# Kernel optimization log

Hardware: AMD Instinct MI355X
Metric: run time of the kernel (lower is better)

The kernel has to match this reference:

```python
"""Hybrid conditioned decoder block: parallel MLA + sliding-window GQA (with sinks and T5 bias) merged by per-channel sigmoid gates, then a squared-ReLU MLP, adaLN-modulated, causal.

Inputs:
  x          (BATCH, SEQ, D_MODEL) float32   residual stream
  c          (BATCH, D_MODEL) float32        per-sequence conditioning vector
  positions  (BATCH, SEQ) int32              absolute token positions (contiguous, per-sequence offset)
Output:
  (BATCH, SEQ, D_MODEL)
"""
import math
import jax, jax.numpy as jnp
from jax import lax

D_MODEL = 1024
BATCH = 4
SEQ = 4096
DEPTH = 1

MLA_HEADS = 8
MLA_Q_RANK = 256
MLA_KV_RANK = 128
MLA_NOPE = 64
MLA_ROPE = 32
MLA_V = 64
SWA_Q_HEADS = 16
SWA_KV_HEADS = 2
SWA_HEAD = 64
WINDOW = 128
BLOCK = 128
REL_BUCKETS = 32
REL_MAX_DIST = 128
D_FF = 4 * D_MODEL
ROPE_THETA = 10000.0
EPS = 1e-6

IN_SIZES = (MLA_Q_RANK, MLA_KV_RANK, MLA_ROPE,
            SWA_Q_HEADS * SWA_HEAD, SWA_KV_HEADS * SWA_HEAD, SWA_KV_HEADS * SWA_HEAD,
            D_MODEL, D_MODEL)
D_IN = sum(IN_SIZES)


def rmsnorm(x, g):
    xf = x.astype(jnp.float32)
    y = xf * lax.rsqrt(jnp.mean(xf * xf, axis=-1, keepdims=True) + EPS)
    return (y * g.astype(jnp.float32)).astype(x.dtype)


def modulate(h, shift, scale):
    return h * (1 + scale[:, None, :]) + shift[:, None, :]


def apply_rope(t, pos):
    half = t.shape[-1] // 2
    inv = ROPE_THETA ** (-jnp.arange(half, dtype=jnp.float32) / half)
    ang = pos.astype(jnp.float32)[..., None] * inv
    cos = jnp.cos(ang)[:, :, None, :]
    sin = jnp.sin(ang)[:, :, None, :]
    t1 = t[..., :half].astype(jnp.float32)
    t2 = t[..., half:].astype(jnp.float32)
    return jnp.concatenate([t1 * cos - t2 * sin, t1 * sin + t2 * cos], axis=-1).astype(t.dtype)


def rel_bucket(rel):
    n = jnp.maximum(rel, 0)
    max_exact = REL_BUCKETS // 2
    nf = jnp.maximum(n, 1).astype(jnp.float32)
    large = max_exact + (jnp.log(nf / max_exact) / math.log(REL_MAX_DIST / max_exact)
                         * (REL_BUCKETS - max_exact)).astype(jnp.int32)
    large = jnp.minimum(large, REL_BUCKETS - 1)
    return jnp.where(n < max_exact, n, large)


def mla_attention(q_lat, kv_lat, k_rope_raw, pos, g_q, g_kv, w_uq, w_ukv):
    B, S, _ = q_lat.shape
    q = jnp.einsum('bsr,rhd->bshd', rmsnorm(q_lat, g_q), w_uq)
    q_nope = q[..., :MLA_NOPE]
    q_pe = apply_rope(q[..., MLA_NOPE:], pos)
    kv = jnp.einsum('bsr,rhd->bshd', rmsnorm(kv_lat, g_kv), w_ukv)
    k_nope = kv[..., :MLA_NOPE]
    v = kv[..., MLA_NOPE:]
    k_pe = apply_rope(k_rope_raw[:, :, None, :], pos)[:, :, 0, :]
    scale = (MLA_NOPE + MLA_ROPE) ** -0.5
    nblk = S // BLOCK
    qn = q_nope.reshape(B, nblk, BLOCK, MLA_HEADS, MLA_NOPE).transpose(1, 0, 2, 3, 4)
    qp = q_pe.reshape(B, nblk, BLOCK, MLA_HEADS, MLA_ROPE).transpose(1, 0, 2, 3, 4)
    k_idx = jnp.arange(S)

    def one_block(args):
        i, qn_i, qp_i = args
        s = (jnp.einsum('bqhd,bkhd->bhqk', qn_i, k_nope)
             + jnp.einsum('bqhd,bkd->bhqk', qp_i, k_pe)).astype(jnp.float32) * scale
        q_idx = i * BLOCK + jnp.arange(BLOCK)
        mask = k_idx[None, :] <= q_idx[:, None]
        s = jnp.where(mask[None, None], s, -jnp.inf)
        p = jax.nn.softmax(s, axis=-1).astype(v.dtype)
        return jnp.einsum('bhqk,bkhd->bqhd', p, v)

    out = lax.map(one_block, (jnp.arange(nblk), qn, qp))
    return out.transpose(1, 0, 2, 3, 4).reshape(B, S, MLA_HEADS * MLA_V)


def swa_attention(q, k, v, pos, sinks, rel_bias):
    B, S = q.shape[0], q.shape[1]
    nblk = S // BLOCK
    G = SWA_Q_HEADS // SWA_KV_HEADS
    qb = q.reshape(B, nblk, BLOCK, SWA_KV_HEADS, G, SWA_HEAD)

    def band(t):
        tb = t.reshape((B, nblk, BLOCK) + t.shape[2:])
        pad = [(0, 0), (1, 0)] + [(0, 0)] * (tb.ndim - 2)
        prev = jnp.pad(tb, pad)[:, :-1]
        return jnp.concatenate([prev, tb], axis=2)

    kb, vb = band(k), band(v)
    s = jnp.einsum('bnqhgd,bnkhd->bnhgqk', qb, kb).astype(jnp.float32) * (SWA_HEAD ** -0.5)
    pq = pos.reshape(B, nblk, BLOCK)
    pk = band(pos)
    bucket = rel_bucket(pq[..., :, None] - pk[..., None, :])
    bias = rel_bias[:, bucket]
    bias = bias.reshape((SWA_KV_HEADS, G) + bias.shape[1:]).transpose(2, 3, 0, 1, 4, 5)
    s = s + bias.astype(jnp.float32)
    a = jnp.arange(BLOCK)[:, None]
    b = jnp.arange(2 * BLOCK)[None, :]
    dist = BLOCK + a - b
    band_ok = (dist >= 0) & (dist < WINDOW)
    blk = jnp.arange(nblk)[:, None, None]
    k_ok = (blk * BLOCK - BLOCK + b[None]) >= 0
    mask = band_ok[None] & k_ok
    s = jnp.where(mask[None, :, None, None], s, -jnp.inf)
    sink = jnp.broadcast_to(
        sinks.reshape(SWA_KV_HEADS, G)[None, None, :, :, None, None].astype(jnp.float32),
        s.shape[:-1] + (1,))
    p = jax.nn.softmax(jnp.concatenate([s, sink], axis=-1), axis=-1)[..., :-1]
    out = jnp.einsum('bnhgqk,bnkhd->bnqhgd', p.astype(vb.dtype), vb)
    return out.reshape(B, S, SWA_Q_HEADS * SWA_HEAD)


def setup_inputs(seed: int = 0) -> dict:
    key = jax.random.key(seed)
    ks = jax.random.split(key, 24)
    f32 = jnp.float32
    nrm = lambda k, shape, s: jax.random.normal(k, shape, f32) * s
    x = jax.random.normal(ks[0], (BATCH, SEQ, D_MODEL), f32)
    c = jax.random.normal(ks[1], (BATCH, D_MODEL), f32)
    start = jax.random.randint(ks[2], (BATCH, 1), 0, 1024, dtype=jnp.int32)
    positions = start + jnp.arange(SEQ, dtype=jnp.int32)[None, :]
    return {
        "x": x,
        "c": c,
        "positions": positions,
        "rel_bias": nrm(ks[3], (SWA_Q_HEADS, REL_BUCKETS), 0.5),
        "ada_w": nrm(ks[4], (DEPTH, D_MODEL, 6 * D_MODEL), 0.5 * D_MODEL ** -0.5),
        "ada_b": nrm(ks[5], (DEPTH, 6 * D_MODEL), 0.02),
        "ln_mix_g": 1.0 + nrm(ks[6], (DEPTH, D_MODEL), 0.01),
        "w_in": nrm(ks[7], (DEPTH, D_MODEL, D_IN), D_MODEL ** -0.5),
        "b_gate": nrm(ks[8], (DEPTH, 2 * D_MODEL), 0.02),
        "mla_q_norm_g": 1.0 + nrm(ks[9], (DEPTH, MLA_Q_RANK), 0.01),
        "mla_kv_norm_g": 1.0 + nrm(ks[10], (DEPTH, MLA_KV_RANK), 0.01),
        "w_uq": nrm(ks[11], (DEPTH, MLA_Q_RANK, MLA_HEADS, MLA_NOPE + MLA_ROPE), MLA_Q_RANK ** -0.5),
        "w_ukv": nrm(ks[12], (DEPTH, MLA_KV_RANK, MLA_HEADS, MLA_NOPE + MLA_V), MLA_KV_RANK ** -0.5),
        "swa_sinks": nrm(ks[13], (DEPTH, SWA_Q_HEADS), 0.5),
        "w_o_mla": nrm(ks[14], (DEPTH, MLA_HEADS * MLA_V, D_MODEL), (MLA_HEADS * MLA_V) ** -0.5),
        "w_o_swa": nrm(ks[15], (DEPTH, SWA_Q_HEADS * SWA_HEAD, D_MODEL), (SWA_Q_HEADS * SWA_HEAD) ** -0.5),
        "w_o": nrm(ks[16], (DEPTH, D_MODEL, D_MODEL), D_MODEL ** -0.5),
        "ln_mlp_g": 1.0 + nrm(ks[17], (DEPTH, D_MODEL), 0.01),
        "w_ff1": nrm(ks[18], (DEPTH, D_MODEL, D_FF), D_MODEL ** -0.5),
        "w_ff2": nrm(ks[19], (DEPTH, D_FF, D_MODEL), D_FF ** -0.5),
        "ln_final_g": 1.0 + nrm(ks[20], (D_MODEL,), 0.01),
    }


def reference(x, c, positions, rel_bias, ada_w, ada_b, ln_mix_g, w_in, b_gate,
              mla_q_norm_g, mla_kv_norm_g, w_uq, w_ukv, swa_sinks, w_o_mla, w_o_swa, w_o,
              ln_mlp_g, w_ff1, w_ff2, ln_final_g):
    B, S, D = x.shape
    HQ, HKV = SWA_Q_HEADS, SWA_KV_HEADS
    bounds = []
    acc = 0
    for sz in IN_SIZES[:-1]:
        acc += sz
        bounds.append(acc)
    for l in range(DEPTH):
        mod = jax.nn.silu(c) @ ada_w[l] + ada_b[l]
        sh1, sc1, ga1, sh2, sc2, ga2 = jnp.split(mod, 6, axis=-1)

        h = modulate(rmsnorm(x, ln_mix_g[l]), sh1, sc1)
        proj = h @ w_in[l]
        q_lat, kv_lat, k_rope, q_s, k_s, v_s, gl_a, gl_b = jnp.split(proj, bounds, axis=-1)

        y_mla = mla_attention(q_lat, kv_lat, k_rope, positions,
                              mla_q_norm_g[l], mla_kv_norm_g[l], w_uq[l], w_ukv[l])
        y_swa = swa_attention(q_s.reshape(B, S, HQ, SWA_HEAD),
                              k_s.reshape(B, S, HKV, SWA_HEAD),
                              v_s.reshape(B, S, HKV, SWA_HEAD),
                              positions, swa_sinks[l], rel_bias)
        g_a = jax.nn.sigmoid(gl_a + b_gate[l, :D])
        g_b = jax.nn.sigmoid(gl_b + b_gate[l, D:])
        merged = g_a * (y_mla @ w_o_mla[l]) + g_b * (y_swa @ w_o_swa[l])
        x = x + ga1[:, None, :] * (merged @ w_o[l])

        h = modulate(rmsnorm(x, ln_mlp_g[l]), sh2, sc2)
        u = jnp.square(jax.nn.relu(h @ w_ff1[l]))
        x = x + ga2[:, None, :] * (u @ w_ff2[l])
    return rmsnorm(x, ln_final_g)
```

## Files before the change

kernel.hip:

```cpp
#include <hip/hip_runtime.h>
#include <cstdio>
#include <cstdint>

#define GAS __attribute__((address_space(1)))
#define LAS __attribute__((address_space(3)))
typedef unsigned short bf16_t;
typedef short bf16x8 __attribute__((ext_vector_type(8)));
typedef short s16x4 __attribute__((ext_vector_type(4)));
typedef float f32x4 __attribute__((ext_vector_type(4)));
typedef float f32x16 __attribute__((ext_vector_type(16)));
typedef unsigned u32x4 __attribute__((ext_vector_type(4)));
typedef unsigned u32x2 __attribute__((ext_vector_type(2)));

constexpr int NB = 4, SEQ = 4096, DM = 1024, M = NB * SEQ, DFF = 4096;
constexpr int NIN = 3840;
constexpr float EPS = 1e-6f;
constexpr float LOG2E = 1.4426950408889634f;
constexpr float C2M = 0.10206207261596575f * LOG2E;
constexpr float C2S = 0.125f * LOG2E;

constexpr size_t MiB = 1u << 20;
constexpr size_t WS_CTL = 0, CTL_ZERO_BYTES = 1 * MiB;
constexpr size_t CTL_SSQ_Q = 256 * 1024, CTL_SSQ_KV = 320 * 1024, CTL_SSQ1 = 384 * 1024, CTL_SSQ2 = 448 * 1024;
constexpr size_t WS_WIN = 1 * MiB;
constexpr size_t WS_WUQ = WS_WIN + (size_t)NIN * 1024 * 2;
constexpr size_t WS_WUKV = WS_WUQ + 768 * 256 * 2;
constexpr size_t WS_WOMLA = WS_WUKV + 1024 * 128 * 2;
constexpr size_t WS_WOSWA = WS_WOMLA + 1024 * 512 * 2;
constexpr size_t WS_WO = WS_WOSWA + 1024 * 1024 * 2;
constexpr size_t WS_W1 = WS_WO + 1024 * 1024 * 2;
constexpr size_t WS_W2 = WS_W1 + (size_t)4096 * 1024 * 2;
constexpr size_t WS_MOD = WS_W2 + (size_t)4096 * 1024 * 2;
constexpr size_t WS_BIAS2 = WS_MOD + 4 * 6144 * 4;
constexpr size_t WS_TB = WS_BIAS2 + 4 * 4096 * 4;
constexpr size_t WS_SMALL_END = WS_TB + 16 * 132 * 4;
static_assert(WS_SMALL_END <= 32 * MiB, "small region");
constexpr size_t WS_QN = 32 * MiB, WS_QP = 48 * MiB, WS_KN = 56 * MiB, WS_VM = 72 * MiB, WS_CS = 88 * MiB, WS_SN = 89 * MiB;
constexpr size_t WS_X1B = 64 * MiB;
constexpr size_t WS_A2 = 32 * MiB;
constexpr size_t WS_QS = 96 * MiB, WS_GA = 128 * MiB, WS_GB = 160 * MiB, WS_QLAT = 192 * MiB, WS_KVLAT = 200 * MiB, WS_KPE = 204 * MiB, WS_KS = 205 * MiB, WS_VS = 209 * MiB;
constexpr size_t WS_U = 96 * MiB;
constexpr size_t WS_H = 224 * MiB, WS_MERGED = 224 * MiB;
constexpr size_t WS_END = 256 * MiB;
constexpr int CW_BAR = 4096, CW_FLAG = 64; constexpr unsigned CTL_READY = 0x5EED600Du;

constexpr int RING_BYTES = 131072, LDSCTL_OFF = RING_BYTES, MISC_OFF = LDSCTL_OFF + 320, LDS_BYTES = 147456;
constexpr int NWAVES = 8;

__device__ __forceinline__ unsigned f2bf(float f) { unsigned u = __builtin_bit_cast(unsigned, f); return (u + 0x7fffu + ((u >> 16) & 1u)) >> 16; }
__device__ __forceinline__ unsigned pk2(float lo, float hi) { return f2bf(lo) | (f2bf(hi) << 16); }
typedef float f32x2_t __attribute__((ext_vector_type(2))); typedef __bf16 bf16x2_t __attribute__((ext_vector_type(2)));
__device__ __forceinline__ unsigned cvt_pk_bf16(float lo, float hi) { f32x2_t v = {lo, hi}; bf16x2_t b = __builtin_convertvector(v, bf16x2_t); return __builtin_bit_cast(unsigned, b); }
__device__ __forceinline__ float bf2f(unsigned short b) { return __builtin_bit_cast(float, (unsigned)b << 16); }
__device__ __forceinline__ u32x2 pack4(f32x4 v) { u32x2 w; w.x = cvt_pk_bf16(v[0], v[1]); w.y = cvt_pk_bf16(v[2], v[3]); return w; }
__device__ __forceinline__ f32x4 unpack4(u32x2 w) { f32x4 v; v[0] = __builtin_bit_cast(float, w.x << 16); v[1] = __builtin_bit_cast(float, w.x & 0xffff0000u); v[2] = __builtin_bit_cast(float, w.y << 16); v[3] = __builtin_bit_cast(float, w.y & 0xffff0000u); return v; }

namespace pg8 {
constexpr int BM = 256, BK = 64, HALF = 128, HTB = HALF * BK * 2, STAGE_BYTES = 8 * HTB, NXCD = 8, WGM = 8;
__host__ __device__ __forceinline__ int lds_byte(int r, int c) { const int st = (r >> 4) * 2 + (c >> 5), rr = r & 15, cc = c & 31, ob = rr * 64 + cc * 2; return st * 1024 + (ob ^ (((ob >> 9) & 1) << 5)); }
__host__ __device__ __forceinline__ void stage_rc(int b, int& R, int& C) { const int st = b / 1024, sb = b % 1024, swz = sb ^ (((sb >> 9) & 1) << 5); R = (st >> 1) * 16 + swz / 64; C = (st & 1) * 32 + (swz % 64) / 2; }
__host__ __device__ __forceinline__ int perm32(int rho) { const int n = rho >> 4, i = rho & 15; return 8 * (i >> 2) + 4 * n + (i & 3); }
struct Unit { int pm, pn; };
__host__ __device__ __forceinline__ int pair_qb(int slot) { const int q = 4 * (slot >> 3) + ((slot & 7) >> 1); return (slot & 1) ? 15 - q : q; }
struct Gemm { const bf16_t* A; const bf16_t* Bt; int M, N, K; const bf16_t* A2; const bf16_t* Bt2; int K2; };
struct StaticOrder {
    int nM, nN, nwg, G, c; bool pp;
    __host__ __device__ void init(int M_, int N_, int G_, int c_, bool pp_ = false) { nM = M_ / BM; nN = N_ / BM; nwg = nM * nN; G = G_; c = c_; pp = pp_; }
    __host__ __device__ bool next(int i, Unit& u) const {
        const long L = (long)i * G + c; if (L >= nwg) return false;
        int wgid = (int)L; { const int q = nwg / NXCD, r = nwg % NXCD, xcd = wgid % NXCD, off = wgid / NXCD; wgid = (xcd < r ? xcd * (q + 1) : r * (q + 1) + (xcd - r) * q) + off; }
        const int nig = WGM * nN, gid = wgid / nig, fm = gid * WGM, gsz = (nM - fm) < WGM ? (nM - fm) : WGM;
        u.pm = fm + ((wgid % nig) % gsz); u.pn = (wgid % nig) / gsz;
        if (pp) u.pm = (u.pm & ~15) | pair_qb(u.pm & 15);
        return true;
    }
};
struct NoTail { template <class... A> __device__ __forceinline__ void operator()(A&&...) const {} };
template <class Epi, bool ALIGN_EPI, class Tail = NoTail, bool TWO = false, int TILED = 0>
__device__ __forceinline__ void gemm_phase(LAS unsigned char* lds, const Gemm g, const StaticOrder& S, const Epi& E, const Tail& T = Tail()) {
    int tid = threadIdx.x; asm volatile("" : "+v"(tid));
    const int wid = __builtin_amdgcn_readfirstlane(tid >> 6), lane = tid & 63, wr = wid >> 2, wc = wid & 3, fr = lane & 15, fq = lane >> 4;
    const int K = g.K, K2 = TWO ? g.K2 : 0, nt1 = K / BK, nt = nt1 + K2 / BK;
    unsigned voffA[2], voffB[2], voffA2[2], voffB2[2];
    constexpr bool TA = (TILED & 1) != 0, TB = (TILED & 2) != 0;
#pragma unroll
    for (int i = 0; i < 2; ++i) { int R, C; stage_rc(tid * 16 + i * 8192, R, C); const int Rb = (R & ~31) + perm32(R & 31);
        voffA[i] = (unsigned)(R * (TA ? BK : K) + C) * 2u; voffB[i] = (unsigned)(Rb * (TB ? BK : K) + C) * 2u;
        voffA2[i] = (unsigned)(R * (TA ? BK : K2) + C) * 2u; voffB2[i] = (unsigned)(Rb * (TB ? BK : K2) + C) * 2u; }
    const size_t kstepA = TA ? (size_t)BM * BK * 2 : (size_t)(BK * 2), kstepB = TB ? (size_t)BM * BK * 2 : (size_t)(BK * 2);
    const size_t hstepA = TA ? (size_t)HALF * BK * 2 : (size_t)HALF * K * 2, hstepA2 = TA ? (size_t)HALF * BK * 2 : (size_t)HALF * K2 * 2;
    const size_t hstepB = TB ? (size_t)HALF * BK * 2 : (size_t)HALF * K * 2, hstepB2 = TB ? (size_t)HALF * BK * 2 : (size_t)HALF * K2 * 2;
    const size_t tstepA = TA ? (size_t)nt1 * BM * BK * 2 : 2 * hstepA, tstepA2 = TA ? (size_t)(nt - nt1) * BM * BK * 2 : 2 * hstepA2;
    const size_t tstepB = TB ? (size_t)nt1 * BM * BK * 2 : 2 * hstepB, tstepB2 = TB ? (size_t)(nt - nt1) * BM * BK * 2 : 2 * hstepB2;
    const unsigned ldsw = (unsigned)wid * 1024u;
    const int aoff = lds_byte(wr * 64 + fr, fq * 8), boff = lds_byte(wc * 32 + fr, fq * 8);
#define PG8_SA(b, h) (((b) * 2 + (h)) * HTB)
#define PG8_SB(b, h) ((4 + (b) * 2 + (h)) * HTB)
#define PG8_STAGE(bufoff, gbase, voff) do { _Pragma("unroll") for (int _i = 0; _i < 2; ++_i) \
        __builtin_amdgcn_global_load_lds((const unsigned*)((const char*)(gbase) + (voff)[_i]), (LAS unsigned*)(lds + (bufoff) + ldsw + _i * 8192), 16, 0, 0); } while (0)
#define PG8_LDA(dst, b, h) do { _Pragma("unroll") for (int m = 0; m < 4; ++m) _Pragma("unroll") for (int k = 0; k < 2; ++k) dst[m][k] = *(const LAS bf16x8*)(lds + PG8_SA(b, h) + aoff + m * 2048 + k * 1024); } while (0)
#define PG8_LDB(dst, b, h) do { _Pragma("unroll") for (int n = 0; n < 2; ++n) _Pragma("unroll") for (int k = 0; k < 2; ++k) dst[n][k] = *(const LAS bf16x8*)(lds + PG8_SB(b, h) + boff + n * 2048 + k * 1024); } while (0)
#define PG8_MMA(ai, bj, At, Bt) do { __builtin_amdgcn_s_setprio(1); _Pragma("unroll") for (int m = 0; m < 4; ++m) _Pragma("unroll") for (int n = 0; n < 2; ++n) _Pragma("unroll") for (int k = 0; k < 2; ++k) \
        acc[ai][bj][m][n] = __builtin_amdgcn_mfma_f32_16x16x32_bf16(Bt[n][k], At[m][k], acc[ai][bj][m][n], 0, 0, 0); __builtin_amdgcn_s_setprio(0); } while (0)
#define PG8_WAIT_V(n) asm volatile("s_waitcnt vmcnt(" #n ")" ::: "memory")
#define PG8_WAIT_L(n) asm volatile("s_waitcnt lgkmcnt(" #n ")" ::: "memory")
#define PG8_BAR __builtin_amdgcn_s_barrier()
#define PG8_SCHED __builtin_amdgcn_sched_barrier(0)
    Unit cur, nxt; int ui = 0;
    if (!S.next(0, cur)) return;
    f32x4 acc[2][2][4][2];
#pragma unroll
    for (int a = 0; a < 2; ++a)
#pragma unroll
        for (int b = 0; b < 2; ++b)
#pragma unroll
            for (int m = 0; m < 4; ++m)
#pragma unroll
                for (int n = 0; n < 2; ++n) acc[a][b][m][n] = (f32x4){0.f, 0.f, 0.f, 0.f};
    bf16x8 At[4][2], B0[2][2], B1[2][2];
    const char* cA = (const char*)g.A + (size_t)cur.pm * tstepA; const char* cB = (const char*)g.Bt + (size_t)cur.pn * tstepB;
    const char* cA2 = TWO ? (const char*)g.A2 + (size_t)cur.pm * tstepA2 : nullptr; const char* cB2 = TWO ? (const char*)g.Bt2 + (size_t)cur.pn * tstepB2 : nullptr;
    PG8_STAGE(PG8_SB(0, 0), cB, voffB); PG8_STAGE(PG8_SB(0, 1), cB + hstepB, voffB); PG8_STAGE(PG8_SA(0, 0), cA, voffA); PG8_STAGE(PG8_SA(0, 1), cA + hstepA, voffA);
    if (wr == 1) PG8_BAR;
    PG8_WAIT_V(2); PG8_BAR;
    PG8_STAGE(PG8_SB(1, 0), cB + kstepB, voffB); PG8_STAGE(PG8_SA(1, 0), cA + kstepA, voffA); PG8_STAGE(PG8_SB(1, 1), cB + hstepB + kstepB, voffB);
    PG8_WAIT_V(6); PG8_BAR;
    for (;;) {
        const bool has_next = S.next(ui + 1, nxt);
        const char* nA = has_next ? (const char*)g.A + (size_t)nxt.pm * tstepA : cA; const char* nB = has_next ? (const char*)g.Bt + (size_t)nxt.pn * tstepB : cB;
        for (int t = 0; t < nt; t += 2) {
            const bool last = (t == nt - 2);
            if constexpr (TWO) { if (t == nt1) E.mid(acc, cur, wr, wc, fr, fq); }
            const bool s1 = !TWO || (t + 1 < nt1), s2 = !TWO || last || (t + 2 < nt1);
            const char* a1 = s1 ? cA + (size_t)(t + 1) * kstepA : cA2 + (size_t)(t + 1 - nt1) * kstepA; const size_t h1 = s1 ? hstepA : hstepA2; const unsigned vA1[2] = {s1 ? voffA[0] : voffA2[0], s1 ? voffA[1] : voffA2[1]};
            const char* a2 = last ? nA : (s2 ? cA + (size_t)(t + 2) * kstepA : cA2 + (size_t)(t + 2 - nt1) * kstepA);
            const char* b2 = last ? nB : (s2 ? cB + (size_t)(t + 2) * kstepB : cB2 + (size_t)(t + 2 - nt1) * kstepB);
            const size_t h2 = s2 ? hstepA : hstepA2, hb2 = s2 ? hstepB : hstepB2; const unsigned vA2[2] = {s2 ? voffA[0] : voffA2[0], s2 ? voffA[1] : voffA2[1]}, vB2[2] = {s2 ? voffB[0] : voffB2[0], s2 ? voffB[1] : voffB2[1]};
            const char* a3 = a2 + kstepA; const char* b3 = b2 + kstepB;
            PG8_LDB(B0, 0, 0); PG8_LDB(B1, 0, 1); PG8_SCHED; PG8_LDA(At, 0, 0); PG8_STAGE(PG8_SA(1, 1), a1 + h1, vA1);
            PG8_WAIT_V(8); PG8_WAIT_L(0); PG8_BAR; PG8_MMA(0, 0, At, B0); PG8_MMA(0, 1, At, B1); PG8_BAR; PG8_SCHED;
            PG8_LDA(At, 0, 1); PG8_STAGE(PG8_SB(0, 0), b2, vB2); PG8_STAGE(PG8_SB(0, 1), b2 + hb2, vB2); PG8_STAGE(PG8_SA(0, 0), a2, vA2);
            PG8_WAIT_V(8); PG8_WAIT_L(0); PG8_BAR; PG8_MMA(1, 0, At, B0); PG8_MMA(1, 1, At, B1); PG8_BAR; PG8_SCHED;
            PG8_LDB(B0, 1, 0); PG8_LDB(B1, 1, 1); PG8_SCHED; PG8_LDA(At, 1, 0); PG8_STAGE(PG8_SA(0, 1), a2 + h2, vA2);
            PG8_WAIT_V(8); PG8_WAIT_L(0); PG8_BAR; PG8_MMA(0, 0, At, B0); PG8_MMA(0, 1, At, B1); PG8_BAR; PG8_SCHED;
            PG8_LDA(At, 1, 1); PG8_STAGE(PG8_SB(1, 0), b3, vB2); PG8_STAGE(PG8_SB(1, 1), b3 + hb2, vB2); PG8_STAGE(PG8_SA(1, 0), a3, vA2);
            PG8_WAIT_V(8); PG8_WAIT_L(0); PG8_BAR; PG8_MMA(1, 0, At, B0); PG8_MMA(1, 1, At, B1); PG8_BAR; PG8_SCHED;
        }
        if constexpr (ALIGN_EPI) { if (wr == 0) PG8_BAR; }
        E(acc, cur, wr, wc, fr, fq);
        if (!has_next) break;
#pragma unroll
        for (int a = 0; a < 2; ++a)
#pragma unroll
            for (int b = 0; b < 2; ++b)
#pragma unroll
                for (int m = 0; m < 4; ++m)
#pragma unroll
                    for (int n = 0; n < 2; ++n) acc[a][b][m][n] = (f32x4){0.f, 0.f, 0.f, 0.f};
        cur = nxt; cA = nA; cB = nB; ++ui;
        if constexpr (TWO) { cA2 = (const char*)g.A2 + (size_t)cur.pm * tstepA2; cB2 = (const char*)g.Bt2 + (size_t)cur.pn * tstepB2; }
        if constexpr (ALIGN_EPI) { if (wr == 1) PG8_BAR; }
    }
    PG8_WAIT_V(0);
    if constexpr (!ALIGN_EPI) { if (wr == 0) PG8_BAR; }
    PG8_BAR;
    T(acc, cur, wr, wc, fr, fq);
#undef PG8_SA
#undef PG8_SB
#undef PG8_STAGE
#undef PG8_LDA
#undef PG8_LDB
#undef PG8_MMA
#undef PG8_WAIT_V
#undef PG8_WAIT_L
#undef PG8_BAR
#undef PG8_SCHED
}
}

#define EPI_ARGS f32x4 (&acc)[2][2][4][2], const pg8::Unit& u, int wr, int wc, int fr, int fq
#define FOR_AI_M _Pragma("unroll") for (int ai = 0; ai < 2; ++ai) _Pragma("unroll") for (int m = 0; m < 4; ++m)
#define FOR_BJ_N _Pragma("unroll") for (int bj = 0; bj < 2; ++bj) _Pragma("unroll") for (int n = 0; n < 2; ++n)
__device__ __forceinline__ float quad_sum(float s) { s += __shfl_xor(s, 16); s += __shfl_xor(s, 32); return s; }
__device__ __forceinline__ float ld_agent(const float* p) { return __hip_atomic_load(p, __ATOMIC_RELAXED, __HIP_MEMORY_SCOPE_AGENT); }
__device__ __forceinline__ float sigmoidf(float v) { return __builtin_amdgcn_rcpf(1.f + __expf(-v)); }

__device__ __forceinline__ u32x4 pack8(f32x4 a, f32x4 b) { u32x4 w; w.x = cvt_pk_bf16(a[0], a[1]); w.y = cvt_pk_bf16(a[2], a[3]); w.z = cvt_pk_bf16(b[0], b[1]); w.w = cvt_pk_bf16(b[2], b[3]); return w; }
__device__ __forceinline__ void unpack8(u32x4 w, f32x4& a, f32x4& b) { a = unpack4((u32x2){w.x, w.y}); b = unpack4((u32x2){w.z, w.w}); }
__device__ __forceinline__ float sumsq8(f32x4 a, f32x4 b) { return ((a[0] * a[0] + a[1] * a[1]) + (a[2] * a[2] + a[3] * a[3])) + ((b[0] * b[0] + b[1] * b[1]) + (b[2] * b[2] + b[3] * b[3])); }
#define FOR_BJ _Pragma("unroll") for (int bj = 0; bj < 2; ++bj)

struct EpiP1 {
    bf16_t *QLAT, *KVLAT, *KPE, *QS, *KS, *VS, *GA, *GB; float *ssq_q, *ssq_kv; const float *cs, *sn, *bgate;
    __device__ __forceinline__ void operator()(EPI_ARGS) const {
        const int pn = u.pn, row0 = u.pm * 256 + wr * 64 + fr, cl = wc * 32 + fq * 8;
        if (pn == 0) {
            FOR_AI_M { const int row = row0 + ai * 128 + m * 16; float s = 0.f;
                FOR_BJ { s += sumsq8(acc[ai][bj][m][0], acc[ai][bj][m][1]); *(u32x4*)(QLAT + (size_t)row * 256 + bj * 128 + cl) = pack8(acc[ai][bj][m][0], acc[ai][bj][m][1]); }
                s = quad_sum(s); if (fq == 0) unsafeAtomicAdd(ssq_q + row, s); }
        } else if (pn == 1) {
            FOR_AI_M { const int row = row0 + ai * 128 + m * 16;
                float s = sumsq8(acc[ai][0][m][0], acc[ai][0][m][1]); *(u32x4*)(KVLAT + (size_t)row * 128 + cl) = pack8(acc[ai][0][m][0], acc[ai][0][m][1]);
                s = quad_sum(s); if (fq == 0) unsafeAtomicAdd(ssq_kv + row, s);
                if (wc == 0) { const f32x4 t1 = acc[ai][1][m][0], t2 = acc[ai][1][m][1]; const f32x4 c = *(const f32x4*)(cs + (size_t)row * 16 + fq * 4), sv = *(const f32x4*)(sn + (size_t)row * 16 + fq * 4);
                    *(u32x4*)(KPE + (size_t)row * 32 + fq * 8) = pack8(t1 * c - t2 * sv, t1 * sv + t2 * c); } }
        } else if (pn < 6) {
            const int cb = (pn - 2) * 256;
            FOR_AI_M { const int row = row0 + ai * 128 + m * 16;
                FOR_BJ *(u32x4*)(QS + (size_t)row * 1024 + cb + bj * 128 + cl) = pack8(acc[ai][bj][m][0] * C2S, acc[ai][bj][m][1] * C2S); }
        } else if (pn == 6) {
            FOR_AI_M { const int row = row0 + ai * 128 + m * 16;
                *(u32x4*)(KS + (size_t)row * 128 + cl) = pack8(acc[ai][0][m][0], acc[ai][0][m][1]); *(u32x4*)(VS + (size_t)row * 128 + cl) = pack8(acc[ai][1][m][0], acc[ai][1][m][1]); }
        } else {
            const int cb = (pn - 7) * 128 + cl; const float* bg = bgate + cb;
            f32x4 ba[2], bb[2];
#pragma unroll
            for (int n = 0; n < 2; ++n) { ba[n] = *(const f32x4*)(bg + n * 4); bb[n] = *(const f32x4*)(bg + 1024 + n * 4); }
            FOR_AI_M { const int row = row0 + ai * 128 + m * 16; f32x4 r[2], gb[2];
#pragma unroll
                for (int n = 0; n < 2; ++n) { const f32x4 va = acc[ai][0][m][n] + ba[n], vb = acc[ai][1][m][n] + bb[n];
#pragma unroll
                    for (int j = 0; j < 4; ++j) { const float eb1 = 1.f + fminf(__expf(-vb[j]), 1e30f); gb[n][j] = __builtin_amdgcn_rcpf(eb1); r[n][j] = eb1 * sigmoidf(va[j]); } }
                *(u32x4*)(GA + (size_t)row * 1024 + cb) = pack8(r[0], r[1]); *(u32x4*)(GB + (size_t)row * 1024 + cb) = pack8(gb[0], gb[1]); }
        }
    }
};
struct EpiQ {
    bf16_t *QN, *QP; const float *ssq_q, *cs, *sn;
    __device__ __forceinline__ void operator()(EPI_ARGS) const {
        const int pn = u.pn, row0 = u.pm * 256 + wr * 64 + fr, cl = wc * 32 + fq * 8;
        if (pn < 2) {
            FOR_AI_M { const int row = row0 + ai * 128 + m * 16; const float rs = __builtin_amdgcn_rsqf(ld_agent(ssq_q + row) * (1.f / 256.f) + EPS) * C2M;
                FOR_BJ *(u32x4*)(QN + (size_t)row * 512 + pn * 256 + bj * 128 + cl) = pack8(acc[ai][bj][m][0] * rs, acc[ai][bj][m][1] * rs); }
        } else {
            FOR_AI_M { const int row = row0 + ai * 128 + m * 16; const float rs = __builtin_amdgcn_rsqf(ld_agent(ssq_q + row) * (1.f / 256.f) + EPS) * C2M;
                const f32x4 c = *(const f32x4*)(cs + (size_t)row * 16 + fq * 4) * rs, sv = *(const f32x4*)(sn + (size_t)row * 16 + fq * 4) * rs;
                FOR_BJ { const f32x4 t1 = acc[ai][bj][m][0], t2 = acc[ai][bj][m][1];
                    *(u32x4*)(QP + (size_t)row * 256 + (bj * 4 + wc) * 32 + fq * 8) = pack8(t1 * c - t2 * sv, t1 * sv + t2 * c); }
                asm volatile("" ::: "memory"); }
        }
    }
};
struct EpiKV {
    bf16_t *KN, *VM; const float* ssq_kv;
    __device__ __forceinline__ void operator()(EPI_ARGS) const {
        const int pn = u.pn, row0 = u.pm * 256 + wr * 64 + fr, cl = wc * 32 + fq * 8; bf16_t* O = (pn < 2 ? KN : VM) + (pn & 1) * 256;
        FOR_AI_M { const int row = row0 + ai * 128 + m * 16; const float rs = __builtin_amdgcn_rsqf(ld_agent(ssq_kv + row) * (1.f / 128.f) + EPS);
            FOR_BJ *(u32x4*)(O + (size_t)row * 512 + bj * 128 + cl) = pack8(acc[ai][bj][m][0] * rs, acc[ai][bj][m][1] * rs); }
    }
};
struct EpiMerge {
    const bf16_t *GA, *GB; bf16_t* T;
    __device__ __forceinline__ void mid(EPI_ARGS) const {
        int row0 = u.pm * 256 + wr * 64 + fr; const int c0 = u.pn * 256 + wc * 32 + fq * 8;
        asm volatile("" : "+v"(row0));
        FOR_AI_M { const int row = row0 + ai * 128 + m * 16;
            FOR_BJ { const size_t off = (size_t)row * 1024 + c0 + bj * 128; f32x4 r0, r1; unpack8(*(const u32x4*)(GA + off), r0, r1);
                acc[ai][bj][m][0] *= r0; acc[ai][bj][m][1] *= r1; }
            if (m & 1) asm volatile("" ::: "memory"); }
    }
    __device__ __forceinline__ void operator()(EPI_ARGS) const {
        const int row0 = u.pm * 256 + wr * 64 + fr, c0 = u.pn * 256 + wc * 32 + fq * 8;
        FOR_AI_M { const int row = row0 + ai * 128 + m * 16;
            FOR_BJ { const size_t off = (size_t)row * 1024 + c0 + bj * 128; f32x4 g0, g1; unpack8(*(const u32x4*)(GB + off), g0, g1);
                *(u32x4*)(T + off) = pack8(g0 * acc[ai][bj][m][0], g1 * acc[ai][bj][m][1]); } }
    }
};
struct EpiX1 {
    const float* x; bf16_t* X1B; bf16_t* A2; float* ssq1; const float* mod; const float* gmlp;
    __device__ __forceinline__ void operator()(EPI_ARGS) const {
        const int row0 = u.pm * 256 + wr * 64 + fr, c0 = u.pn * 256 + wc * 32 + fq * 8; const float* mb = mod + (size_t)(u.pm >> 4) * 6144;
        f32x4 ga[2][2], gm[2][2];
        FOR_BJ_N { const int c = c0 + bj * 128 + n * 4; ga[bj][n] = *(const f32x4*)(mb + 2 * 1024 + c); gm[bj][n] = (*(const f32x4*)(mb + 4 * 1024 + c) + 1.f) * *(const f32x4*)(gmlp + c); }
        FOR_AI_M { const int row = row0 + ai * 128 + m * 16; float s = 0.f;
            FOR_BJ { const size_t off = (size_t)row * 1024 + c0 + bj * 128;
                const f32x4 v0 = __builtin_nontemporal_load((const f32x4*)(x + off)) + ga[bj][0] * acc[ai][bj][m][0], v1 = __builtin_nontemporal_load((const f32x4*)(x + off + 4)) + ga[bj][1] * acc[ai][bj][m][1];
                s += sumsq8(v0, v1); *(u32x4*)(X1B + off) = pack8(v0, v1); *(u32x4*)(A2 + ((size_t)(u.pm * 16 + u.pn * 4 + bj * 2 + (wc >> 1)) * 256 + (row & 255)) * 64 + (wc & 1) * 32 + fq * 8) = pack8(v0 * gm[bj][0], v1 * gm[bj][1]); }
            s = quad_sum(s); if (fq == 0) unsafeAtomicAdd(ssq1 + row, s); }
    }
};
struct EpiFF1 {
    bf16_t* U; const float* ssq1; const float* bias2;
    __device__ __forceinline__ void operator()(EPI_ARGS) const {
        const int row0 = u.pm * 256 + wr * 64 + fr, c0 = u.pn * 256 + wc * 32 + fq * 8; const float* bb = bias2 + (size_t)(u.pm >> 4) * 4096;
        f32x4 bv[2][2];
        FOR_BJ_N bv[bj][n] = *(const f32x4*)(bb + c0 + bj * 128 + n * 4);
        FOR_AI_M { const int row = row0 + ai * 128 + m * 16; const float rs = __builtin_amdgcn_rsqf(ld_agent(ssq1 + row) * (1.f / 1024.f) + EPS);
            FOR_BJ { f32x4 v0 = acc[ai][bj][m][0] * rs + bv[bj][0], v1 = acc[ai][bj][m][1] * rs + bv[bj][1];
                v0[0] = fmaxf(v0[0], 0.f); v0[1] = fmaxf(v0[1], 0.f); v0[2] = fmaxf(v0[2], 0.f); v0[3] = fmaxf(v0[3], 0.f); v1[0] = fmaxf(v1[0], 0.f); v1[1] = fmaxf(v1[1], 0.f); v1[2] = fmaxf(v1[2], 0.f); v1[3] = fmaxf(v1[3], 0.f);
                *(u32x4*)(U + ((size_t)(u.pm * 64 + u.pn * 4 + bj * 2 + (wc >> 1)) * 256 + (row & 255)) * 64 + (wc & 1) * 32 + fq * 8) = pack8(v0 * v0, v1 * v1); } }
    }
};
struct EpiX2 {
    const bf16_t* X1B; float* X; float* ssq2; const float* mod; bool fuse;
    __device__ __forceinline__ void operator()(EPI_ARGS) const {
        const int row0 = u.pm * 256 + wr * 64 + fr, c0 = u.pn * 256 + wc * 32 + fq * 8; const float* mb = mod + (size_t)(u.pm >> 4) * 6144;
        f32x4 ga[2][2];
        FOR_BJ_N ga[bj][n] = *(const f32x4*)(mb + 5 * 1024 + c0 + bj * 128 + n * 4);
        FOR_AI_M { const int row = row0 + ai * 128 + m * 16; float s = 0.f;
            FOR_BJ { const size_t off = (size_t)row * 1024 + c0 + bj * 128; f32x4 x0, x1v; unpack8(*(const u32x4*)(X1B + off), x0, x1v);
                const f32x4 v0 = x0 + ga[bj][0] * acc[ai][bj][m][0], v1 = x1v + ga[bj][1] * acc[ai][bj][m][1];
                s += sumsq8(v0, v1); if (fuse) { acc[ai][bj][m][0] = v0; acc[ai][bj][m][1] = v1; } else { *(f32x4*)(X + off) = v0; *(f32x4*)(X + off + 4) = v1; } }
            s = quad_sum(s); if (fq == 0) unsafeAtomicAdd(ssq2 + row, s); }
    }
};
namespace att {
constexpr int VB = 8192;
constexpr float THR = 8.f;
__device__ __forceinline__ void glds16(const void* g, LAS unsigned char* l) { unsigned keep; const unsigned dst = (unsigned)__builtin_amdgcn_readfirstlane((int)(unsigned)(uintptr_t)l);
    asm volatile("s_mov_b32 %0, m0\n\ts_mov_b32 m0, %2\n\ts_nop 0\n\tglobal_load_lds_dwordx4 %1, off\n\ts_mov_b32 m0, %0" : "=&s"(keep) : "v"(g), "s"(dst) : "memory"); }
__device__ __forceinline__ s16x4 vtr(const LAS unsigned char* p) { return __builtin_bit_cast(s16x4, __builtin_amdgcn_ds_read_tr16_b64_v4i16((LAS s16x4*)p)); }
__device__ __forceinline__ float max3(float a, float b, float c) { return fmaxf(fmaxf(a, b), c); }
#define ATT_WAITBAR_N(n) do { if ((n) == 0) ATT_WAITBAR(0); else if ((n) == 1) ATT_WAITBAR(1); else if ((n) == 2) ATT_WAITBAR(2); else ATT_WAITBAR(3); } while (0)
#define ATT_WAITBAR(N) do { asm volatile("s_waitcnt vmcnt(" #N ") lgkmcnt(0)" ::: "memory"); __builtin_amdgcn_s_barrier(); asm volatile("" ::: "memory"); } while (0)
struct State { float m; f32x16 negm, lacc, o[2]; };
#define SBAR() __builtin_amdgcn_sched_barrier(0)
#define K_RD(i) asm volatile("ds_read_b128 %0, %1 offset:%c2" : "=v"(kf[i]) : "v"(kaddr), "i"(((i) >> 1) * 2048 + ((i) & 1) * 512) : "memory")
#define V_RD(i) asm volatile("ds_read_b64_tr_b16 %0, %1 offset:%c2" : "=v"(vf[i]) : "v"(vaddr), "i"(((((i) >> 1) & 3) * 1024) + (((i) & 1) * 512)) : "memory")
template <int NKS> __device__ __forceinline__ void k_issue(bf16x8* kf, unsigned kaddr) {
    K_RD(0); K_RD(1); K_RD(2); K_RD(3); K_RD(4); K_RD(5); K_RD(6); K_RD(7);
    if constexpr (NKS == 6) { K_RD(8); K_RD(9); K_RD(10); K_RD(11); }
}
template <int NKS> __device__ __forceinline__ void k_fence(bf16x8* kf) {
    if constexpr (NKS == 6) asm volatile("" : "+v"(kf[0]), "+v"(kf[1]), "+v"(kf[2]), "+v"(kf[3]), "+v"(kf[4]), "+v"(kf[5]), "+v"(kf[6]), "+v"(kf[7]), "+v"(kf[8]), "+v"(kf[9]), "+v"(kf[10]), "+v"(kf[11]));
    else asm volatile("" : "+v"(kf[0]), "+v"(kf[1]), "+v"(kf[2]), "+v"(kf[3]), "+v"(kf[4]), "+v"(kf[5]), "+v"(kf[6]), "+v"(kf[7]));
}
__device__ __forceinline__ void v_issue(s16x4* vf, unsigned vaddr) {
    V_RD(0); V_RD(1); V_RD(2); V_RD(3); V_RD(4); V_RD(5); V_RD(6); V_RD(7);
}
__device__ __forceinline__ void v_wait(s16x4* vf) {
    asm volatile("s_waitcnt lgkmcnt(0)" : "+v"(vf[0]), "+v"(vf[1]), "+v"(vf[2]), "+v"(vf[3]), "+v"(vf[4]), "+v"(vf[5]), "+v"(vf[6]), "+v"(vf[7]));
}
__device__ __forceinline__ void v_wait8(s16x4* vf) {
    asm volatile("s_waitcnt lgkmcnt(8)" : "+v"(vf[0]), "+v"(vf[1]), "+v"(vf[2]), "+v"(vf[3]), "+v"(vf[4]), "+v"(vf[5]), "+v"(vf[6]), "+v"(vf[7]));
}
__device__ __forceinline__ void k_wait8_4(bf16x8* kf) {
    asm volatile("s_waitcnt lgkmcnt(8)" : "+v"(kf[0]), "+v"(kf[1]), "+v"(kf[2]), "+v"(kf[3]), "+v"(kf[4]), "+v"(kf[5]), "+v"(kf[6]), "+v"(kf[7]));
}
template <int NKS> __device__ __forceinline__ void k_wait(bf16x8* kf) {
    if constexpr (NKS == 6) asm volatile("s_waitcnt lgkmcnt(0)" : "+v"(kf[0]), "+v"(kf[1]), "+v"(kf[2]), "+v"(kf[3]), "+v"(kf[4]), "+v"(kf[5]), "+v"(kf[6]), "+v"(kf[7]), "+v"(kf[8]), "+v"(kf[9]), "+v"(kf[10]), "+v"(kf[11]));
    else asm volatile("s_waitcnt lgkmcnt(0)" : "+v"(kf[0]), "+v"(kf[1]), "+v"(kf[2]), "+v"(kf[3]), "+v"(kf[4]), "+v"(kf[5]), "+v"(kf[6]), "+v"(kf[7]));
}
template <int NKS> __device__ __forceinline__ void qk_mma(f32x16& p0, f32x16& p1, const bf16x8* kf, const bf16x8* qr, const f32x16& negm) {
#pragma unroll
    for (int ks = 0; ks < NKS; ++ks) {
        if (ks == 0) { p0 = __builtin_amdgcn_mfma_f32_32x32x16_bf16(kf[0], qr[0], negm, 0, 0, 0); p1 = __builtin_amdgcn_mfma_f32_32x32x16_bf16(kf[1], qr[0], negm, 0, 0, 0); }
        else { p0 = __builtin_amdgcn_mfma_f32_32x32x16_bf16(kf[2 * ks], qr[ks], p0, 0, 0, 0); p1 = __builtin_amdgcn_mfma_f32_32x32x16_bf16(kf[2 * ks + 1], qr[ks], p1, 0, 0, 0); }
    }
}
__device__ __forceinline__ void decide(f32x16& c0, f32x16& c1, bool first, State& st) {
    float a = max3(c0[0], c0[1], c1[0]), b = max3(c0[2], c0[3], c1[1]); a = max3(a, c1[2], c1[3]);
#pragma unroll
    for (int r = 4; r < 16; r += 4) { a = max3(a, c0[r], c0[r + 1]); b = max3(b, c0[r + 2], c0[r + 3]); a = max3(a, c1[r], c1[r + 1]); b = max3(b, c1[r + 2], c1[r + 3]); }
    float mx = fmaxf(a, b);
    { auto rr = __builtin_amdgcn_permlane32_swap(__float_as_uint(mx), __float_as_uint(mx), false, false); mx = fmaxf(__uint_as_float(rr[0]), __uint_as_float(rr[1])); }
    if (first || __any(mx > THR)) {
        const float dl = first ? mx : fmaxf(mx, 0.f), f = __builtin_amdgcn_exp2f(-dl);
        st.m += dl;
#pragma unroll
        for (int r = 0; r < 16; ++r) { c0[r] -= dl; c1[r] -= dl; st.negm[r] = -st.m; st.o[0][r] *= f; st.o[1][r] *= f; st.lacc[r] *= f; }
    }
}
__device__ __forceinline__ void exp_pack(f32x16& p0, f32x16& p1, bf16x8* pa) {
#pragma unroll
    for (int r = 0; r < 16; ++r) { p0[r] = __builtin_amdgcn_exp2f(p0[r]); p1[r] = __builtin_amdgcn_exp2f(p1[r]); }
    u32x4 w0 = {cvt_pk_bf16(p0[0], p0[1]), cvt_pk_bf16(p0[2], p0[3]), cvt_pk_bf16(p0[4], p0[5]), cvt_pk_bf16(p0[6], p0[7])};
    u32x4 w1 = {cvt_pk_bf16(p0[8], p0[9]), cvt_pk_bf16(p0[10], p0[11]), cvt_pk_bf16(p0[12], p0[13]), cvt_pk_bf16(p0[14], p0[15])};
    u32x4 w2 = {cvt_pk_bf16(p1[0], p1[1]), cvt_pk_bf16(p1[2], p1[3]), cvt_pk_bf16(p1[4], p1[5]), cvt_pk_bf16(p1[6], p1[7])};
    u32x4 w3 = {cvt_pk_bf16(p1[8], p1[9]), cvt_pk_bf16(p1[10], p1[11]), cvt_pk_bf16(p1[12], p1[13]), cvt_pk_bf16(p1[14], p1[15])};
    pa[0] = __builtin_bit_cast(bf16x8, w0); pa[1] = __builtin_bit_cast(bf16x8, w1); pa[2] = __builtin_bit_cast(bf16x8, w2); pa[3] = __builtin_bit_cast(bf16x8, w3);
}
template <bool LSUM> __device__ __forceinline__ void pv_mma(f32x16& o, f32x16& lacc, const s16x4* vf, const bf16x8* pa) {
    const u32x4 onew = {0x3f803f80u, 0x3f803f80u, 0x3f803f80u, 0x3f803f80u}; const bf16x8 ones = __builtin_bit_cast(bf16x8, onew);
#pragma unroll
    for (int ks = 0; ks < 4; ++ks) {
        if (LSUM) lacc = __builtin_amdgcn_mfma_f32_32x32x16_bf16(ones, pa[ks], lacc, 0, 0, 0);
        const s16x4 lo = vf[ks * 2], hh = vf[ks * 2 + 1];
        const bf16x8 v = {lo[0], lo[1], lo[2], lo[3], hh[0], hh[1], hh[2], hh[3]};
        o = __builtin_amdgcn_mfma_f32_32x32x16_bf16(v, pa[ks], o, 0, 0, 0);
    }
}
__device__ __forceinline__ void store_o(bf16_t* orow, const f32x16* o, float inv, int hi) {
#pragma unroll
    for (int d0 = 0; d0 < 2; ++d0)
#pragma unroll
        for (int g = 0; g < 4; ++g) { f32x4 v = {o[d0][4 * g], o[d0][4 * g + 1], o[d0][4 * g + 2], o[d0][4 * g + 3]}; *(u32x2*)(orow + d0 * 32 + 8 * g + 4 * hi) = pack4(v * inv); }
}

constexpr int MLA_KB = 12288, MLA_NK = 4, MLA_NV = 4, MLA_V0 = MLA_NK * MLA_KB, MLA_LDS = MLA_V0 + MLA_NV * VB;
__device__ __forceinline__ void mla_mask(f32x16& p0, f32x16& p1, int t, int qrow, int hi) {
    const int kb = 64 * t + 4 * hi;
#pragma unroll
    for (int r = 0; r < 16; ++r) { const int kv = kb + (r & 3) + 8 * (r >> 2); if (kv > qrow) p0[r] = -INFINITY; if (kv + 32 > qrow) p1[r] = -INFINITY; }
}
struct St2 { float m, l; f32x16 o[2], negm; };
__device__ __forceinline__ bf16x8 ldv2(const LAS unsigned char* p) { const s16x4 lo = vtr(p), hh = vtr(p + 512); return (bf16x8){lo[0], lo[1], lo[2], lo[3], hh[0], hh[1], hh[2], hh[3]}; }
template <bool DO_PV, bool DO_QK>
__device__ __forceinline__ float mla_iter(f32x16& s0, f32x16& s1, f32x16& n0, f32x16& n1, const bf16x8* pin, bf16x8* pout, St2& st, const bf16x8* qr,
                                          const LAS unsigned char* kslot, const LAS unsigned char* vslot, bool MASK, bool first, bool grpB, int nis, int t, int qrow, int r32, int hi, int lane) {
    const LAS unsigned char* vp = vslot + ((lane >> 4) & 1) * 32 + (lane & 3) * 8 + (4 * hi + ((lane & 15) >> 2)) * 64;
    const LAS unsigned char* kb = kslot + hi * 1024 + r32 * 16;
    if (MASK) mla_mask(s0, s1, t, qrow, hi);
#define LDV(ks, d0) (DO_PV ? ldv2(vp + (d0) * 4096 + (ks) * 1024) : (bf16x8){0, 0, 0, 0, 0, 0, 0, 0})
#define LDK(ks, hf) (DO_QK ? *(const LAS bf16x8*)(kb + (ks) * 2048 + (hf) * 512) : (bf16x8){0, 0, 0, 0, 0, 0, 0, 0})
    const bf16x8 fr0 = LDV(0, 0);
    const bf16x8 fr1 = LDV(0, 1);
    const bf16x8 fr2 = LDV(1, 0);
    const bf16x8 fr3 = LDV(1, 1);
    if (DO_PV) st.o[0] = __builtin_amdgcn_mfma_f32_32x32x16_bf16(fr0, pin[0], st.o[0], 0, 0, 0);
    float a = max3(s0[0], s0[1], s1[0]), b = max3(s0[2], s0[3], s1[1]);
    a = max3(a, s1[2], s1[3]);
    a = max3(a, s0[4], s0[5]); b = max3(b, s0[6], s0[7]);
    a = max3(a, s1[4], s1[5]); b = max3(b, s1[6], s1[7]);
    asm volatile("" : "+v"(a), "+v"(b));
    SBAR();
    const bf16x8 fr4 = LDV(2, 0);
    if (DO_PV) st.o[1] = __builtin_amdgcn_mfma_f32_32x32x16_bf16(fr1, pin[0], st.o[1], 0, 0, 0);
    a = max3(a, s0[8], s0[9]); b = max3(b, s0[10], s0[11]);
    a = max3(a, s1[8], s1[9]); b = max3(b, s1[10], s1[11]);
    a = max3(a, s0[12], s0[13]); b = max3(b, s0[14], s0[15]);
    a = max3(a, s1[12], s1[13]); b = max3(b, s1[14], s1[15]);
    asm volatile("" : "+v"(a), "+v"(b));
    SBAR();
    const bf16x8 fr5 = LDV(2, 1);
    if (DO_PV) st.o[0] = __builtin_amdgcn_mfma_f32_32x32x16_bf16(fr2, pin[1], st.o[0], 0, 0, 0);
    float mx = fmaxf(a, b);
    { auto rr = __builtin_amdgcn_permlane32_swap(__float_as_uint(mx), __float_as_uint(mx), false, false); mx = fmaxf(__uint_as_float(rr[0]), __uint_as_float(rr[1])); }
    asm volatile("" : "+v"(mx));
    SBAR();
    const bf16x8 fr6 = LDV(3, 0);
    if (DO_PV) st.o[1] = __builtin_amdgcn_mfma_f32_32x32x16_bf16(fr3, pin[1], st.o[1], 0, 0, 0);
    float f = 1.f;
    if (first || __any(mx > THR)) {
        const float dl = (first || mx > THR) ? mx : 0.f; f = __builtin_amdgcn_exp2f(-dl); st.m += dl;
        _Pragma("unroll") for (int r = 0; r < 16; ++r) { s0[r] -= dl; s1[r] -= dl; st.negm[r] = -st.m; }
    }
    float sum = 0.f;
    u32x4 w0 = {0u, 0u, 0u, 0u}, w1 = w0, w2 = w0, w3 = w0;
    SBAR();
    const bf16x8 fr7 = LDV(3, 1);
    if (DO_PV) st.o[0] = __builtin_amdgcn_mfma_f32_32x32x16_bf16(fr4, pin[2], st.o[0], 0, 0, 0);
    s0[0] = __builtin_amdgcn_exp2f(s0[0]); sum += s0[0];
    s0[1] = __builtin_amdgcn_exp2f(s0[1]); sum += s0[1];
    asm volatile("" : "+v"(sum));
    SBAR();
    const bf16x8 fr8 = LDK(0, 0);
    if (DO_PV) st.o[1] = __builtin_amdgcn_mfma_f32_32x32x16_bf16(fr5, pin[2], st.o[1], 0, 0, 0);
    s0[2] = __builtin_amdgcn_exp2f(s0[2]); sum += s0[2];
    s0[3] = __builtin_amdgcn_exp2f(s0[3]); sum += s0[3];
    w0[0] = cvt_pk_bf16(s0[0], s0[1]);
    asm volatile("" : "+v"(sum), "+v"(w0));
    SBAR();
    const bf16x8 fr9 = LDK(0, 1);
    if (DO_PV) st.o[0] = __builtin_amdgcn_mfma_f32_32x32x16_bf16(fr6, pin[3], st.o[0], 0, 0, 0);
    s0[4] = __builtin_amdgcn_exp2f(s0[4]); sum += s0[4];
    s0[5] = __builtin_amdgcn_exp2f(s0[5]); sum += s0[5];
    w0[1] = cvt_pk_bf16(s0[2], s0[3]);
    asm volatile("" : "+v"(sum), "+v"(w0));
    SBAR();
    const bf16x8 fr10 = LDK(1, 0);
    if (DO_PV) st.o[1] = __builtin_amdgcn_mfma_f32_32x32x16_bf16(fr7, pin[3], st.o[1], 0, 0, 0);
    s0[6] = __builtin_amdgcn_exp2f(s0[6]); sum += s0[6];
    s0[7] = __builtin_amdgcn_exp2f(s0[7]); sum += s0[7];
    w0[2] = cvt_pk_bf16(s0[4], s0[5]);
    asm volatile("" : "+v"(sum), "+v"(w0));
    SBAR();
    if (grpB) ATT_WAITBAR_N(nis);
    const bf16x8 fr11 = LDK(1, 1);
    if (DO_QK) n0 = __builtin_amdgcn_mfma_f32_32x32x16_bf16(fr8, qr[0], st.negm, 0, 0, 0);
    s0[8] = __builtin_amdgcn_exp2f(s0[8]); sum += s0[8];
    s0[9] = __builtin_amdgcn_exp2f(s0[9]); sum += s0[9];
    w0[3] = cvt_pk_bf16(s0[6], s0[7]);
    asm volatile("" : "+v"(sum), "+v"(w0));
    SBAR();
    const bf16x8 fr12 = LDK(2, 0);
    if (DO_QK) n1 = __builtin_amdgcn_mfma_f32_32x32x16_bf16(fr9, qr[0], st.negm, 0, 0, 0);
    s0[10] = __builtin_amdgcn_exp2f(s0[10]); sum += s0[10];
    s0[11] = __builtin_amdgcn_exp2f(s0[11]); sum += s0[11];
    w1[0] = cvt_pk_bf16(s0[8], s0[9]);
    asm volatile("" : "+v"(sum), "+v"(w1));
    SBAR();
    const bf16x8 fr13 = LDK(2, 1);
    if (DO_QK) n0 = __builtin_amdgcn_mfma_f32_32x32x16_bf16(fr10, qr[1], n0, 0, 0, 0);
    s0[12] = __builtin_amdgcn_exp2f(s0[12]); sum += s0[12];
    s0[13] = __builtin_amdgcn_exp2f(s0[13]); sum += s0[13];
    w1[1] = cvt_pk_bf16(s0[10], s0[11]);
    asm volatile("" : "+v"(sum), "+v"(w1));
    SBAR();
    const bf16x8 fr14 = LDK(3, 0);
    if (DO_QK) n1 = __builtin_amdgcn_mfma_f32_32x32x16_bf16(fr11, qr[1], n1, 0, 0, 0);
    s0[14] = __builtin_amdgcn_exp2f(s0[14]); sum += s0[14];
    s0[15] = __builtin_amdgcn_exp2f(s0[15]); sum += s0[15];
    w1[2] = cvt_pk_bf16(s0[12], s0[13]);
    asm volatile("" : "+v"(sum), "+v"(w1));
    SBAR();
    const bf16x8 fr15 = LDK(3, 1);
    if (DO_QK) n0 = __builtin_amdgcn_mfma_f32_32x32x16_bf16(fr12, qr[2], n0, 0, 0, 0);
    s1[0] = __builtin_amdgcn_exp2f(s1[0]); sum += s1[0];
    s1[1] = __builtin_amdgcn_exp2f(s1[1]); sum += s1[1];
    w1[3] = cvt_pk_bf16(s0[14], s0[15]);
    asm volatile("" : "+v"(sum), "+v"(w1));
    SBAR();
    const bf16x8 fr16 = LDK(4, 0);
    if (DO_QK) n1 = __builtin_amdgcn_mfma_f32_32x32x16_bf16(fr13, qr[2], n1, 0, 0, 0);
    s1[2] = __builtin_amdgcn_exp2f(s1[2]); sum += s1[2];
    s1[3] = __builtin_amdgcn_exp2f(s1[3]); sum += s1[3];
    w2[0] = cvt_pk_bf16(s1[0], s1[1]);
    asm volatile("" : "+v"(sum), "+v"(w2));
    SBAR();
    const bf16x8 fr17 = LDK(4, 1);
    if (DO_QK) n0 = __builtin_amdgcn_mfma_f32_32x32x16_bf16(fr14, qr[3], n0, 0, 0, 0);
    s1[4] = __builtin_amdgcn_exp2f(s1[4]); sum += s1[4];
    s1[5] = __builtin_amdgcn_exp2f(s1[5]); sum += s1[5];
    w2[1] = cvt_pk_bf16(s1[2], s1[3]);
    asm volatile("" : "+v"(sum), "+v"(w2));
    SBAR();
    const bf16x8 fr18 = LDK(5, 0);
    if (DO_QK) n1 = __builtin_amdgcn_mfma_f32_32x32x16_bf16(fr15, qr[3], n1, 0, 0, 0);
    s1[6] = __builtin_amdgcn_exp2f(s1[6]); sum += s1[6];
    s1[7] = __builtin_amdgcn_exp2f(s1[7]); sum += s1[7];
    w2[2] = cvt_pk_bf16(s1[4], s1[5]);
    asm volatile("" : "+v"(sum), "+v"(w2));
    SBAR();
    const bf16x8 fr19 = LDK(5, 1);
    if (DO_QK) n0 = __builtin_amdgcn_mfma_f32_32x32x16_bf16(fr16, qr[4], n0, 0, 0, 0);
    s1[8] = __builtin_amdgcn_exp2f(s1[8]); sum += s1[8];
    s1[9] = __builtin_amdgcn_exp2f(s1[9]); sum += s1[9];
    w2[3] = cvt_pk_bf16(s1[6], s1[7]);
    asm volatile("" : "+v"(sum), "+v"(w2));
    SBAR();
    if (DO_QK) n1 = __builtin_amdgcn_mfma_f32_32x32x16_bf16(fr17, qr[4], n1, 0, 0, 0);
    s1[10] = __builtin_amdgcn_exp2f(s1[10]); sum += s1[10];
    s1[11] = __builtin_amdgcn_exp2f(s1[11]); sum += s1[11];
    w3[0] = cvt_pk_bf16(s1[8], s1[9]);
    asm volatile("" : "+v"(sum), "+v"(w3));
    SBAR();
    if (DO_QK) n0 = __builtin_amdgcn_mfma_f32_32x32x16_bf16(fr18, qr[5], n0, 0, 0, 0);
    s1[12] = __builtin_amdgcn_exp2f(s1[12]); sum += s1[12];
    s1[13] = __builtin_amdgcn_exp2f(s1[13]); sum += s1[13];
    w3[1] = cvt_pk_bf16(s1[10], s1[11]);
    asm volatile("" : "+v"(sum), "+v"(w3));
    SBAR();
    if (DO_QK) n1 = __builtin_amdgcn_mfma_f32_32x32x16_bf16(fr19, qr[5], n1, 0, 0, 0);
    s1[14] = __builtin_amdgcn_exp2f(s1[14]); sum += s1[14];
    s1[15] = __builtin_amdgcn_exp2f(s1[15]); sum += s1[15];
    w3[2] = cvt_pk_bf16(s1[12], s1[13]);
    asm volatile("" : "+v"(sum), "+v"(w3));
    SBAR();
    w3[3] = cvt_pk_bf16(s1[14], s1[15]);
    st.l = st.l * f + sum;
    pout[0] = __builtin_bit_cast(bf16x8, w0); pout[1] = __builtin_bit_cast(bf16x8, w1); pout[2] = __builtin_bit_cast(bf16x8, w2); pout[3] = __builtin_bit_cast(bf16x8, w3);
#undef LDV
#undef LDK
    return f;
}
__device__ __forceinline__ void mla_unit2(int b, int h, int qb, const bf16_t* QN, const bf16_t* QP, const bf16_t* KN, const bf16_t* KPE, const bf16_t* VM, bf16_t* O, LAS unsigned char* shm) {
    int tid = threadIdx.x; asm volatile("" : "+v"(tid));
    const int lane = tid & 63, r32 = lane & 31, hi = lane >> 5, wid = __builtin_amdgcn_readfirstlane(tid >> 6);
    const size_t rb = (size_t)b * SEQ; const int q0 = qb * 256, qrow = q0 + wid * 32 + r32, NT = (q0 + 256) / 64;
    const bf16_t* ksrc = KN + (rb + lane) * 512 + h * 64 + wid * 8;
    const bf16_t* psrc = KPE + (rb + lane) * 32 + (wid & 3) * 8;
    const bf16_t* vsrc = VM + (rb + 16 * (wid & 3) + (lane >> 2)) * 512 + h * 64 + (wid >> 2) * 32 + (lane & 3) * 8;
    const int npk = wid < 4 ? 2 : 1;
#define MLA_DMA_K(t, s) do { LAS unsigned char* sl_ = shm + (s) * MLA_KB; glds16(ksrc + (size_t)(t) * 64 * 512, sl_ + wid * 1024); if (wid < 4) glds16(psrc + (size_t)(t) * 64 * 32, sl_ + (8 + wid) * 1024); } while (0)
#define MLA_DMA_V(t, s) glds16(vsrc + (size_t)(t) * 64 * 512, shm + MLA_V0 + (s) * VB + wid * 1024)
    MLA_DMA_K(0, 0); MLA_DMA_K(1, 1);
    bf16x8 qr[6];
#pragma unroll
    for (int ks = 0; ks < 4; ++ks) qr[ks] = *(const bf16x8*)(QN + (rb + qrow) * 512 + h * 64 + ks * 16 + hi * 8);
#pragma unroll
    for (int ks = 0; ks < 2; ++ks) qr[4 + ks] = *(const bf16x8*)(QP + (rb + qrow) * 256 + h * 32 + ks * 16 + hi * 8);
    MLA_DMA_K(2, 2); MLA_DMA_V(0, 0);
    St2 st; st.m = 0.f; st.l = 0.f; st.o[0] = f32x16{}; st.o[1] = f32x16{}; st.negm = f32x16{};
    ATT_WAITBAR_N(npk + 1);
    f32x16 sa0, sa1, sb0, sb1; bf16x8 pb[4];
    { const LAS unsigned char* kb = shm + hi * 1024 + r32 * 16;
#pragma unroll
      for (int ks = 0; ks < 6; ++ks) { const bf16x8 k0 = *(const LAS bf16x8*)(kb + ks * 2048), k1 = *(const LAS bf16x8*)(kb + ks * 2048 + 512);
          if (ks == 0) { sa0 = __builtin_amdgcn_mfma_f32_32x32x16_bf16(k0, qr[0], f32x16{}, 0, 0, 0); sa1 = __builtin_amdgcn_mfma_f32_32x32x16_bf16(k1, qr[0], f32x16{}, 0, 0, 0); }
          else { sa0 = __builtin_amdgcn_mfma_f32_32x32x16_bf16(k0, qr[ks], sa0, 0, 0, 0); sa1 = __builtin_amdgcn_mfma_f32_32x32x16_bf16(k1, qr[ks], sa1, 0, 0, 0); } } }
    float fprev = 1.f; const bool grpB = wid >= 4;
#define MLA_ITER(PV, QK, I, SC0, SC1, SN0, SN1) do { const int i_ = (I); int nis = 0; \
        if (i_ + 3 < NT) { MLA_DMA_K(i_ + 3, (i_ + 3) & 3); nis += npk; } \
        if (i_ + 1 < NT) { MLA_DMA_V(i_ + 1, (i_ + 1) & 3); nis += 1; } \
        if (__any(fprev != 1.f)) { _Pragma("unroll") for (int r = 0; r < 16; ++r) { st.o[0][r] *= fprev; st.o[1][r] *= fprev; } } \
        fprev = mla_iter<PV, QK>(SC0, SC1, SN0, SN1, pb, pb, st, qr, shm + ((i_ + 1) & 3) * MLA_KB, shm + MLA_V0 + ((i_ - 1) & 3) * VB, i_ >= NT - 4, i_ == 0, grpB, nis, i_, qrow, r32, hi, lane); \
        if (!grpB) ATT_WAITBAR_N(nis); } while (0)
    MLA_ITER(false, true, 0, sa0, sa1, sb0, sb1);
    for (int i = 1; i < NT - 1; i += 2) {
        MLA_ITER(true, true, i, sb0, sb1, sa0, sa1);
        MLA_ITER(true, true, i + 1, sa0, sa1, sb0, sb1);
    }
    MLA_ITER(true, false, NT - 1, sb0, sb1, sa0, sa1);
#undef MLA_ITER
    if (__any(fprev != 1.f)) {
#pragma unroll
        for (int r = 0; r < 16; ++r) { st.o[0][r] *= fprev; st.o[1][r] *= fprev; } }
    { const LAS unsigned char* vp = shm + MLA_V0 + ((NT - 1) & 3) * VB + ((lane >> 4) & 1) * 32 + (lane & 3) * 8 + (4 * hi + ((lane & 15) >> 2)) * 64;
#pragma unroll
      for (int ks = 0; ks < 4; ++ks)
#pragma unroll
          for (int d0 = 0; d0 < 2; ++d0) { const s16x4 lo = vtr(vp + d0 * 4096 + ks * 1024), hh = vtr(vp + d0 * 4096 + ks * 1024 + 512);
              const bf16x8 v = {lo[0], lo[1], lo[2], lo[3], hh[0], hh[1], hh[2], hh[3]};
              st.o[d0] = __builtin_amdgcn_mfma_f32_32x32x16_bf16(v, pb[ks], st.o[d0], 0, 0, 0); } }
#undef MLA_DMA_K
#undef MLA_DMA_V
    float l = st.l; { auto rr = __builtin_amdgcn_permlane32_swap(__float_as_uint(l), __float_as_uint(l), false, false); l = __uint_as_float(rr[0]) + __uint_as_float(rr[1]); }
    store_o(O + (rb + qrow) * 512 + h * 64, st.o, __builtin_amdgcn_rcpf(l), hi);
    ATT_WAITBAR(0);
}
constexpr int SWA_KB = 8192, SWA_V0 = 4 * SWA_KB;
constexpr int SWA_TB_OFF = MLA_LDS, SWA_PK_OFF = SWA_TB_OFF + 16 * 132 * 4, SWA_FLG_OFF = SWA_PK_OFF + 1024, SWA_TBX_OFF = SWA_FLG_OFF + 64;
static_assert(SWA_TBX_OFF + 16 * 384 * 4 <= RING_BYTES, "attention LDS map");
static_assert(SWA_V0 + 4 * VB <= SWA_TB_OFF, "SWA band below the bias table");
__device__ __forceinline__ void swa_mask_bias(f32x16& p0, f32x16& p1, int t, int a, int pq, const LAS int* pk, const LAS float* tb, int hi) {
    const int kb = 64 * t + 4 * hi;
#pragma unroll
    for (int r = 0; r < 16; ++r) {
        const int bk0 = kb + (r & 3) + 8 * (r >> 2), bk1 = bk0 + 32;
        const int d0 = min(max(pq - pk[bk0], 0), 128), d1 = min(max(pq - pk[bk1], 0), 128);
        p0[r] = (bk0 > a && bk0 <= a + 128) ? p0[r] + tb[d0] : -INFINITY;
        p1[r] = (bk1 > a && bk1 <= a + 128) ? p1[r] + tb[d1] : -INFINITY; }
}
__device__ __forceinline__ void swa_mask_bias_contig(f32x16& p0, f32x16& p1, int t, int a, const LAS float* tbx, int hi) {
    const int db = 128 + a - 64 * t - 4 * hi; const LAS float* tp = tbx + (128 + db - 59);
#pragma unroll
    for (int r = 0; r < 16; ++r) { const int cr = (r & 3) + 8 * (r >> 2); p0[r] += tp[59 - cr]; p1[r] += tp[27 - cr]; }
}
__device__ __forceinline__ void swa_unit(int b, int n, int kvh, const bf16_t* QS, const bf16_t* KS, const bf16_t* VS, bf16_t* O, const int* pos, const float* sinks, LAS unsigned char* shm) {
    int tid = threadIdx.x; asm volatile("" : "+v"(tid));
    const int lane = tid & 63, r32 = lane & 31, hi = lane >> 5, wid = __builtin_amdgcn_readfirstlane(tid >> 6);
    const size_t rb = (size_t)b * SEQ; const int a0 = (wid & 3) * 32, a = a0 + r32, qrow = n * 128 + a;
    const int kt0 = n == 0 ? 2 : 0; const long band0 = (long)rb + n * 128 - 128;
    const bf16_t* ksrc = KS + (band0 + lane) * 128 + kvh * 64 + wid * 8;
    const bf16_t* vsrc = VS + (band0 + 16 * (wid & 3) + (lane >> 2)) * 128 + kvh * 64 + (wid >> 2) * 32 + (lane & 3) * 8;
    for (int t = kt0; t < 4; ++t) { glds16(ksrc + (long)t * 64 * 128, shm + t * SWA_KB + wid * 1024); glds16(vsrc + (long)t * 64 * 128, shm + SWA_V0 + t * VB + wid * 1024); }
    LAS int* pk = (LAS int*)(shm + SWA_PK_OFF); LAS int* flg = (LAS int*)(shm + SWA_FLG_OFF);
    if (tid < 256) { const long r = band0 + tid; const bool valid = r >= (long)rb; const int p = valid ? pos[r] : 0; pk[tid] = p;
        const bool ok = !valid || (p - tid == pos[rb + n * 128] - 128); const bool all = __all(ok); if (lane == 0) flg[wid] = all ? 1 : 0; }
    const int pq = pos[rb + qrow];
    const int tlo = a0 >= 64 ? (kt0 > 1 ? kt0 : 1) : kt0, thi = a0 >= 64 ? 3 : 2;
    const bf16_t* qsrc = QS + (rb + qrow) * 1024 + (kvh * 8 + (wid >> 2)) * 64 + hi * 8;
    bf16x8 qn[4];
#pragma unroll
    for (int ks = 0; ks < 4; ++ks) qn[ks] = *(const bf16x8*)(qsrc + ks * 16);
    ATT_WAITBAR(0);
    const bool contig = __builtin_amdgcn_readfirstlane(flg[0] & flg[1] & flg[2] & flg[3]) != 0;
    const unsigned lds0 = (unsigned)(uintptr_t)shm, klane = lds0 + hi * 1024 + r32 * 16, vlane = lds0 + SWA_V0 + ((lane >> 4) & 1) * 32 + (lane & 3) * 8 + (4 * hi + ((lane & 15) >> 2)) * 64;
    for (int hp = 0; hp < 4; ++hp) {
        const int head = kvh * 8 + 2 * hp + (wid >> 2);
        bf16x8 qr[4];
#pragma unroll
        for (int ks = 0; ks < 4; ++ks) qr[ks] = qn[ks];
        if (hp < 3) {
#pragma unroll
            for (int ks = 0; ks < 4; ++ks) qn[ks] = *(const bf16x8*)(qsrc + (hp + 1) * 128 + ks * 16);
        }
        const LAS float* tb = (const LAS float*)(shm + SWA_TB_OFF) + head * 132; const LAS float* tbx = (const LAS float*)(shm + SWA_TBX_OFF) + head * 384;
        State st; st.m = sinks[head] * LOG2E; st.o[0] = f32x16{}; st.o[1] = f32x16{};
#pragma unroll
        for (int r = 0; r < 16; ++r) { st.negm[r] = -st.m; st.lacc[r] = 1.f; }
        bf16x8 kf[8]; k_issue<4>(kf, klane + tlo * SWA_KB);
        for (int t = tlo; t <= thi; ++t) {
            s16x4 vf[8], vg[8]; bf16x8 pa[4]; f32x16 c0, c1;
            v_issue(vf, vlane + t * VB);
            SBAR();
            k_wait8_4(kf);
            SBAR();
            v_issue(vg, vlane + t * VB + 4096);
            SBAR();
            qk_mma<4>(c0, c1, kf, qr, st.negm);
            if (contig) swa_mask_bias_contig(c0, c1, t, a, tbx, hi); else swa_mask_bias(c0, c1, t, a, pq, pk, tb, hi);
            decide(c0, c1, false, st);
            exp_pack(c0, c1, pa);
            SBAR();
            if (t < thi) k_issue<4>(kf, klane + (t + 1) * SWA_KB);
            SBAR();
            if (t < thi) { v_wait8(vf); v_wait8(vg); } else { v_wait(vf); v_wait(vg); }
            SBAR();
            pv_mma<true>(st.o[0], st.lacc, vf, pa);
            pv_mma<false>(st.o[1], st.lacc, vg, pa);
        }
        store_o(O + (rb + qrow) * 1024 + head * 64, st.o, __builtin_amdgcn_rcpf(st.lacc[0]), hi);
    }
    ATT_WAITBAR(0);
}
}

#define XB_TMO      128
#define XB_XCNT(j)  (256  + 64 * (j))
#define XB_XSUB(j)  (1280 + 64 * (j))
#define XB_XGEN(j)  (2304 + 64 * (j))
#define XB_TOP      3328
#define XB_TOPGEN   3392
#define XCD_BAR_WORDS 3456
#define XB_SPIN_CAP (1u << 18)
__device__ __forceinline__ unsigned xb_ld(unsigned* p)              { return __hip_atomic_load(p, __ATOMIC_RELAXED, __HIP_MEMORY_SCOPE_AGENT); }
__device__ __forceinline__ unsigned xb_add(unsigned* p, unsigned v) { return __hip_atomic_fetch_add(p, v, __ATOMIC_RELAXED, __HIP_MEMORY_SCOPE_AGENT); }
__device__ __forceinline__ unsigned xb_xcc_id() { return (unsigned)__builtin_amdgcn_s_getreg((3 << 11) | 20) & 0xFu; }
#define XB_SPIN(cond, bar) do { unsigned _sp = 0; while (cond) { __builtin_amdgcn_s_sleep(1); \
    if ((++_sp & 255u) == 0u) { if (xb_ld(&(bar)[XB_TMO])) break; if (_sp > XB_SPIN_CAP) { atomicAdd(&(bar)[XB_TMO], 1u); break; } } } } while (0)
#define XB_EARLY_INV() asm volatile("buffer_inv sc1" ::: "memory")
struct XcdBarrier { unsigned* bar; unsigned x; volatile LAS unsigned* st; };
__device__ __forceinline__ XcdBarrier xcd_barrier_post(unsigned* bar, volatile LAS unsigned* st) {
    XcdBarrier b; b.bar = bar; b.x = xb_xcc_id(); b.st = st;
    if (threadIdx.x == 0) st[2] = xb_add(&bar[XB_XCNT(b.x)], 1u);
    return b;
}
__device__ __forceinline__ void xcd_barrier_complete(unsigned* bar, unsigned x, unsigned& nloc, unsigned& nx) {
    const unsigned G = gridDim.x * gridDim.y * gridDim.z;
    unsigned sum, cnt, mine, sp = 0u;
    for (;;) {
        sum = 0u; cnt = 0u; mine = 0u;
#pragma unroll
        for (unsigned j = 0; j < 16; ++j) { const unsigned c = xb_ld(&bar[XB_XCNT(j)]); sum += c; cnt += (c > 0u) ? 1u : 0u; mine = (j == x) ? c : mine; }
        if (sum == G) break;
        __builtin_amdgcn_s_sleep(1);
        if ((++sp & 255u) == 0u) { if (xb_ld(&bar[XB_TMO])) break; if (sp > XB_SPIN_CAP) { atomicAdd(&bar[XB_TMO], 1u); break; } }
    }
    nloc = mine > 0u ? mine : 1u; nx = cnt > 0u ? cnt : 1u;
}
__device__ __forceinline__ void xcd_barrier(const XcdBarrier& b) {
    asm volatile("s_waitcnt vmcnt(0)" ::: "memory");
    __syncthreads();
    if (threadIdx.x == 0) {
        unsigned* bar = b.bar;
        __builtin_amdgcn_s_waitcnt(0);
        unsigned nloc = b.st[0], nx = b.st[1];
        if (nloc == 0u) { xcd_barrier_complete(bar, b.x, nloc, nx); b.st[0] = nloc; b.st[1] = nx; }
        const unsigned old = xb_add(&bar[XB_XSUB(b.x)], 1u);
        const unsigned gen = old / nloc;
        if (old + 1u == (gen + 1u) * nloc) {
            __builtin_amdgcn_fence(__ATOMIC_RELEASE, "agent");
            asm volatile("s_waitcnt vmcnt(0)" ::: "memory");
            const unsigned og = xb_add(&bar[XB_TOP], 1u);
            const unsigned tg = og / nx;
            if (og + 1u == (tg + 1u) * nx) xb_add(&bar[XB_TOPGEN], 1u);
            else XB_SPIN(xb_ld(&bar[XB_TOPGEN]) == tg, bar);
            __builtin_amdgcn_fence(__ATOMIC_ACQUIRE, "agent");
            xb_add(&bar[XB_XGEN(b.x)], 1u);
            asm volatile("s_waitcnt vmcnt(0)" ::: "memory");
        } else {
            XB_EARLY_INV();
            XB_SPIN(xb_ld(&bar[XB_XGEN(b.x)]) == gen, bar);
            asm volatile("s_waitcnt vmcnt(0)" ::: "memory");
        }
    }
    __syncthreads();
}

#define XT_CNT(t)  (XCD_BAR_WORDS + 2048 + 64 * (t))
#define XT_GEN(t)  (XCD_BAR_WORDS + 2048 + 4096 + 64 * (t))
__device__ __forceinline__ void team_barrier(const XcdBarrier& b) {
    asm volatile("s_waitcnt vmcnt(0)" ::: "memory");
    __syncthreads();
    if (threadIdx.x == 0) {
        unsigned* bar = b.bar; const unsigned c = b.st[4], team = ((c & 7u) << 3) | ((c >> 3) & 7u);
        const unsigned old = xb_add(&bar[XT_CNT(team)], 1u);
        XB_EARLY_INV();
        const unsigned gen = old >> 2;
        if ((old & 3u) == 3u) xb_add(&bar[XT_GEN(team)], 1u);
        else XB_SPIN(xb_ld(&bar[XT_GEN(team)]) == gen, bar);
        asm volatile("s_waitcnt vmcnt(0)" ::: "memory");
    }
    __syncthreads();
}
#define XD_CNT(t)  (XCD_BAR_WORDS + 2048 + 8192 + 64 * (t))
#define XD_GEN(t)  (XCD_BAR_WORDS + 2048 + 8192 + 2048 + 64 * (t))
__device__ __forceinline__ void pair_barrier(const XcdBarrier& b) {
    asm volatile("s_waitcnt vmcnt(0)" ::: "memory");
    __syncthreads();
    if (threadIdx.x == 0) {
        unsigned* bar = b.bar; const unsigned c = b.st[4], dt = ((c & 7u) << 2) | ((c >> 4) & 3u);
        const unsigned old = xb_add(&bar[XD_CNT(dt)], 1u);
        XB_EARLY_INV();
        const unsigned gen = old >> 3;
        if ((old & 7u) == 7u) xb_add(&bar[XD_GEN(dt)], 1u);
        else XB_SPIN(xb_ld(&bar[XD_GEN(dt)]) == gen, bar);
        asm volatile("s_waitcnt vmcnt(0)" ::: "memory");
    }
    __syncthreads();
}
__device__ __forceinline__ void chain_setup(const XcdBarrier& b) {
    if (threadIdx.x == 0) {
        const unsigned G = gridDim.x; unsigned slot = 0, nx = 0; bool uni = (G % 8u) == 0u;
#pragma unroll
        for (unsigned j = 0; j < 16; ++j) { const unsigned c = xb_ld(&b.bar[XB_XCNT(j)]); if (c) { ++nx; if (c != G / 8u) uni = false; if (j < b.x) ++slot; } }
        const bool ok = uni && nx == 8u && G == 256u && b.st[2] < G / 8u;
        b.st[3] = ok ? 1u : 0u; b.st[4] = ok ? b.st[2] * 8u + slot : blockIdx.x;
    }
    __syncthreads();
}
struct TailFinal {
    float* out; const float* ssq2; const float* gfin; XcdBarrier bar; bool fuse, local;
    __device__ __forceinline__ void operator()(EPI_ARGS) const {
        if (!fuse) return;
        if (local) team_barrier(bar); else xcd_barrier(bar);
        const int row0 = u.pm * 256 + wr * 64 + fr, c0 = u.pn * 256 + wc * 32 + fq * 8;
        f32x4 gf[2][2];
        FOR_BJ_N gf[bj][n] = *(const f32x4*)(gfin + c0 + bj * 128 + n * 4);
        FOR_AI_M { const int row = row0 + ai * 128 + m * 16; const float rs = __builtin_amdgcn_rsqf(ld_agent(ssq2 + row) * (1.f / 1024.f) + EPS);
            FOR_BJ_N __builtin_nontemporal_store(acc[ai][bj][m][n] * rs * gf[bj][n], (f32x4*)(out + (size_t)row * 1024 + c0 + bj * 128 + n * 4)); }
    }
};
__device__ __forceinline__ float wave_sum(float v) {
#pragma unroll
    for (int o = 1; o < 64; o <<= 1) v += __shfl_xor(v, o);
    return v;
}
__device__ __forceinline__ int ropepos(int d) { return 8 * ((d >> 2) & 3) + 4 * (d >> 4) + (d & 3); }
template <int MAP> __device__ __forceinline__ int wmap(int n) {
    if (MAP == 1) { if (n >= 384 && n < 416) return 384 + ropepos(n - 384); if (n < 416) return n; if (n < 1696) return n + 96;
        const int g = n - 1696, c = g & 1023; return 1792 + (c >> 7) * 256 + (g >> 10) * 128 + (c & 127); }
    if (MAP == 2) { const int h = n / 96, d = n - h * 96; return d < 64 ? h * 64 + d : 512 + h * 32 + ropepos(d - 64); }
    if (MAP == 3) { const int h = n >> 7, d = n & 127; return d < 64 ? h * 64 + d : 512 + h * 64 + (d - 64); }
    return n;
}
template <int MAP, bool TILED = false> __device__ __forceinline__ void transpose_item(const float* W, int K, int N, bf16_t* WT, const float* rs, LAS float* scr, int item, int lane) {
    const int nblk = N / 32, kb = item / nblk, nb = item % nblk, k0 = 64 * kb, n0 = 32 * nb;
    float wv[32];
#pragma unroll
    for (int i = 0; i < 32; ++i) wv[i] = __builtin_nontemporal_load(W + (size_t)(k0 + 2 * i + (lane >> 5)) * N + n0 + (lane & 31));
#pragma unroll
    for (int i = 0; i < 32; ++i) { const int kk = 2 * i + (lane >> 5); float v = wv[i]; if (rs) v *= rs[k0 + kk]; scr[kk * 33 + (lane & 31)] = v; }
    asm volatile("s_waitcnt lgkmcnt(0)" ::: "memory");
    const int c = lane & 7;
#pragma unroll
    for (int j = 0; j < 4; ++j) { const int n = (lane >> 3) + 8 * j; const LAS float* s = scr + (8 * c) * 33 + n;
        u32x4 o; o.x = pk2(s[0 * 33], s[1 * 33]); o.y = pk2(s[2 * 33], s[3 * 33]); o.z = pk2(s[4 * 33], s[5 * 33]); o.w = pk2(s[6 * 33], s[7 * 33]);
        const int nn = wmap<MAP>(n0 + n);
        if (TILED) *(u32x4*)(WT + ((size_t)((nn >> 8) * (K >> 6) + kb) * 256 + (nn & 255)) * 64 + 8 * c) = o;
        else *(u32x4*)(WT + (size_t)nn * K + k0 + 8 * c) = o; }
    asm volatile("s_waitcnt lgkmcnt(0)" ::: "memory");
}
__device__ const float ROPE_INV[16] = {1.0f, 0.5623413251903491f, 0.31622776601683794f, 0.1778279410038923f, 0.1f, 0.05623413251903491f, 0.03162277660168379f, 0.01778279410038923f,
    0.01f, 0.005623413251903491f, 0.0031622776601683794f, 0.0017782794100389228f, 0.001f, 0.0005623413251903491f, 0.00031622776601683794f, 0.00017782794100389227f};

struct Args { const void* in[21]; float* out; unsigned char* ws; };
__device__ __forceinline__ int otid() { int t = threadIdx.x; asm volatile("" : "+v"(t)); return t; }
#define PHASE_IDS const int tid = otid(), lane = tid & 63, wave = __builtin_amdgcn_readfirstlane(tid >> 6), gw = vcu * NWAVES + wave; (void)lane; (void)gw

__global__ void __launch_bounds__(NWAVES * 64, 2) fwd_mega(Args args) {
    extern __shared__ __attribute__((aligned(16))) unsigned char lds_raw[];
    LAS unsigned char* lds = (LAS unsigned char*)lds_raw;
    volatile LAS unsigned* MISC = (volatile LAS unsigned*)(lds + MISC_OFF);
    const int G = gridDim.x, bx = blockIdx.x, vcu = (G % 8 == 0) ? (bx % 8) * (G / 8) + bx / 8 : bx;
    const int NGW = G * NWAVES;
    unsigned char* ws = args.ws;
    const float* x = (const float*)args.in[0]; const float* cvec = (const float*)args.in[1]; const int* pos = (const int*)args.in[2]; const float* rel_bias = (const float*)args.in[3];
    const float* ada_w = (const float*)args.in[4]; const float* ada_b = (const float*)args.in[5]; const float* ln_mix_g = (const float*)args.in[6]; const float* w_in = (const float*)args.in[7];
    const float* b_gate = (const float*)args.in[8]; const float* g_q = (const float*)args.in[9]; const float* g_kv = (const float*)args.in[10]; const float* w_uq = (const float*)args.in[11];
    const float* w_ukv = (const float*)args.in[12]; const float* sinks = (const float*)args.in[13]; const float* w_o_mla = (const float*)args.in[14]; const float* w_o_swa = (const float*)args.in[15];
    const float* w_o = (const float*)args.in[16]; const float* ln_mlp_g = (const float*)args.in[17]; const float* w_ff1 = (const float*)args.in[18]; const float* w_ff2 = (const float*)args.in[19];
    const float* ln_final_g = (const float*)args.in[20];
    float* out = args.out;
    unsigned* ctl = (unsigned*)(ws + WS_CTL);
    float* ssq_q = (float*)(ws + CTL_SSQ_Q); float* ssq_kv = (float*)(ws + CTL_SSQ_KV); float* ssq1 = (float*)(ws + CTL_SSQ1); float* ssq2 = (float*)(ws + CTL_SSQ2);
    bf16_t* Win_t = (bf16_t*)(ws + WS_WIN); bf16_t* Wuq_t = (bf16_t*)(ws + WS_WUQ); bf16_t* Wukv_t = (bf16_t*)(ws + WS_WUKV); bf16_t* Womla_t = (bf16_t*)(ws + WS_WOMLA);
    bf16_t* Woswa_t = (bf16_t*)(ws + WS_WOSWA); bf16_t* Wo_t = (bf16_t*)(ws + WS_WO); bf16_t* W1_t = (bf16_t*)(ws + WS_W1); bf16_t* W2_t = (bf16_t*)(ws + WS_W2);
    float* mod = (float*)(ws + WS_MOD); float* bias2 = (float*)(ws + WS_BIAS2); float* tbg = (float*)(ws + WS_TB);
    bf16_t* QN = (bf16_t*)(ws + WS_QN); bf16_t* QP = (bf16_t*)(ws + WS_QP); bf16_t* KN = (bf16_t*)(ws + WS_KN); bf16_t* VM = (bf16_t*)(ws + WS_VM);
    float* cs = (float*)(ws + WS_CS); float* sn = (float*)(ws + WS_SN); bf16_t* A2 = (bf16_t*)(ws + WS_A2); bf16_t* X1B = (bf16_t*)(ws + WS_X1B);
    bf16_t* QS = (bf16_t*)(ws + WS_QS); bf16_t* GA = (bf16_t*)(ws + WS_GA); bf16_t* GB = (bf16_t*)(ws + WS_GB); bf16_t* QLAT = (bf16_t*)(ws + WS_QLAT); bf16_t* KVLAT = (bf16_t*)(ws + WS_KVLAT);
    bf16_t* KPE = (bf16_t*)(ws + WS_KPE); bf16_t* KS = (bf16_t*)(ws + WS_KS); bf16_t* VS = (bf16_t*)(ws + WS_VS); bf16_t* U = (bf16_t*)(ws + WS_U);
    bf16_t* YMLA = QN; bf16_t* YSWA = QS;
    bf16_t* H = (bf16_t*)(ws + WS_H); bf16_t* MERGED = (bf16_t*)(ws + WS_MERGED);

    { PHASE_IDS; for (int i = tid; i < (LDS_BYTES - LDSCTL_OFF) / 4; i += NWAVES * 64) ((LAS unsigned*)(lds + LDSCTL_OFF))[i] = 0u; }
    __syncthreads();
    { PHASE_IDS; unsigned* flag = ctl + CW_FLAG;
      if (bx == 0) { if (tid < 278) __hip_atomic_store(ctl + CW_BAR + 64 * tid, 0u, __ATOMIC_RELAXED, __HIP_MEMORY_SCOPE_AGENT);
          asm volatile("s_waitcnt vmcnt(0)" ::: "memory"); __syncthreads();
          if (tid == 0) __hip_atomic_store(flag, CTL_READY, __ATOMIC_RELAXED, __HIP_MEMORY_SCOPE_AGENT); }
      if (tid == 0) { unsigned sp = 0; while (xb_ld(flag) != CTL_READY && ++sp < (1u << 22)) __builtin_amdgcn_s_sleep(1); }
      __syncthreads(); }
    XcdBarrier bar = xcd_barrier_post(ctl + CW_BAR, MISC + 8);
    __syncthreads();
    const int spec_cx = (bar.x < 8u && MISC[8 + 2] < 32u && gridDim.x == 256u) ? (int)(MISC[8 + 2] * 8u + bar.x) : -1;
    f32x4 pfx[8][4];
    { PHASE_IDS; (void)gw; const int rb_ = spec_cx >= 0 ? (spec_cx & 7) * 2048 + ((spec_cx >> 3) & 7) * 256 + (spec_cx >> 6) * 64 + wave * 8 : 0;
#pragma unroll
      for (int q = 0; q < 8; ++q) { const f32x4* xr = (const f32x4*)(x + (size_t)(rb_ + q) * 1024) + lane;
#pragma unroll
          for (int j = 0; j < 4; ++j) pfx[q][j] = __builtin_nontemporal_load(xr + 64 * j); } }

    for (int strip = vcu; strip < 192; strip += G) {
        PHASE_IDS;
        LAS float* sl = (LAS float*)lds; LAS float* part = (LAS float*)(lds + 16384);
        for (int i = tid; i < 4096; i += 512) { const float v = cvec[i]; sl[i] = v / (1.f + __expf(-v)); }
        __syncthreads();
        const int n0 = strip * 32, c4 = lane & 7, kr = lane >> 3;
        const float* Wp = ada_w + (size_t)(128 * wave + kr) * 6144 + n0 + 4 * c4;
        f32x4 wv[16];
#pragma unroll
        for (int i = 0; i < 16; ++i) wv[i] = __builtin_nontemporal_load((const f32x4*)(Wp + (size_t)8 * i * 6144));
        f32x4 a0 = {0.f, 0.f, 0.f, 0.f}, a1 = a0, a2 = a0, a3 = a0;
#pragma unroll
        for (int i = 0; i < 16; ++i) { const int k = 128 * wave + 8 * i + kr; a0 += wv[i] * sl[k]; a1 += wv[i] * sl[1024 + k]; a2 += wv[i] * sl[2048 + k]; a3 += wv[i] * sl[3072 + k]; }
#pragma unroll
        for (int o = 8; o < 64; o <<= 1)
#pragma unroll
            for (int j = 0; j < 4; ++j) { a0[j] += __shfl_xor(a0[j], o); a1[j] += __shfl_xor(a1[j], o); a2[j] += __shfl_xor(a2[j], o); a3[j] += __shfl_xor(a3[j], o); }
        if (lane < 8) { *(LAS f32x4*)(part + (wave * 4 + 0) * 32 + 4 * c4) = a0; *(LAS f32x4*)(part + (wave * 4 + 1) * 32 + 4 * c4) = a1; *(LAS f32x4*)(part + (wave * 4 + 2) * 32 + 4 * c4) = a2; *(LAS f32x4*)(part + (wave * 4 + 3) * 32 + 4 * c4) = a3; }
        __syncthreads();
        if (tid < 128) { const int b = tid >> 5, c = tid & 31; float s = 0.f;
#pragma unroll
            for (int w = 0; w < 8; ++w) s += part[(w * 4 + b) * 32 + c];
            mod[b * 6144 + n0 + c] = s + ada_b[n0 + c]; }
        __syncthreads();
    }
    {
        PHASE_IDS;
        LAS float* scr = (LAS float*)(lds + wave * 16384);
        constexpr int I_WIN = 16 * 117, I_WUQ = 4 * 24, I_WUKV = 2 * 32;
        constexpr int NITEMS = I_WIN + I_WUQ + I_WUKV;
        for (int it = gw; it < NITEMS; it += NGW) {
            int r = it;
            if (r < I_WIN) { transpose_item<1>(w_in, 1024, 3744, Win_t, nullptr, scr, r, lane); continue; } r -= I_WIN;
            if (r < I_WUQ) { transpose_item<2>(w_uq, 256, 768, Wuq_t, g_q, scr, r, lane); continue; } r -= I_WUQ;
            transpose_item<3>(w_ukv, 128, 1024, Wukv_t, g_kv, scr, r, lane);
        }
        { const int nfree = G > 192 ? G - 192 : G, fi = G > 192 ? vcu - 192 : vcu;
          if (fi >= 0) { constexpr int I_WOMLA = 8 * 32, I_WOSWA = 16 * 32, I_WO = 16 * 32;
            for (int it = fi * NWAVES + wave; it < I_WOMLA + I_WOSWA + I_WO; it += nfree * NWAVES) {
                int r = it;
                if (r < I_WOMLA) { transpose_item<0>(w_o_mla, 512, 1024, Womla_t, nullptr, scr, r, lane); continue; } r -= I_WOMLA;
                if (r < I_WOSWA) { transpose_item<0>(w_o_swa, 1024, 1024, Woswa_t, nullptr, scr, r, lane); continue; } r -= I_WOSWA;
                transpose_item<0>(w_o, 1024, 1024, Wo_t, nullptr, scr, r, lane);
            } } }
        const int gt = vcu * 512 + tid, NGT = G * 512;
        for (int i = gt; i < 96 * 1024 / 8; i += NGT) *(u32x4*)(Win_t + (size_t)416 * 1024 + (size_t)i * 8) = (u32x4){0u, 0u, 0u, 0u};
        for (int i = gt; i < M * 16; i += NGT) { const int mrow = i >> 4, fi = i & 15; const float ang = (float)pos[mrow] * ROPE_INV[fi];
            double t = (double)ang * 0.15915494309189535; t -= floor(t); const float f = (float)t; cs[i] = __builtin_amdgcn_cosf(f); sn[i] = __builtin_amdgcn_sinf(f); }
        for (int i = gt; i < 4 * M; i += NGT) __hip_atomic_store((unsigned*)(ws + CTL_SSQ_Q) + i, 0u, __ATOMIC_RELAXED, __HIP_MEMORY_SCOPE_AGENT);
        for (int i = gt; i < 16 * 132; i += NGT) { const int hh = i / 132, rel = i - hh * 132; int bkt = rel;
            if (rel >= 16) { const float v = __logf((float)rel * (1.f / 16.f)) * (16.f / 2.0794415416798357f); bkt = 16 + (int)v; if (bkt > 31) bkt = 31; }
            tbg[i] = rel_bias[hh * 32 + bkt] * LOG2E; }
    }
    xcd_barrier(bar);
    if (bx == 0 && threadIdx.x == 0) __hip_atomic_store(ctl + CW_FLAG, 0u, __ATOMIC_RELAXED, __HIP_MEMORY_SCOPE_AGENT);
    chain_setup(bar);
#define chain_local (__builtin_amdgcn_readfirstlane((int)MISC[8 + 3]) != 0)
#define cx __builtin_amdgcn_readfirstlane((int)MISC[8 + 4])

#define P1A_ROW(V, mrow) do { const float* mb = mod + (size_t)((mrow) >> 12) * 6144; float s_ = 0.f; \
        _Pragma("unroll") for (int j = 0; j < 4; ++j) s_ += (V[j][0] * V[j][0] + V[j][1] * V[j][1]) + (V[j][2] * V[j][2] + V[j][3] * V[j][3]); \
        const float rstd_ = __builtin_amdgcn_rsqf(wave_sum(s_) * (1.f / 1024.f) + EPS); \
        _Pragma("unroll") for (int j = 0; j < 4; ++j) { const int c = 4 * lane + 256 * j; const f32x4 g = *(const f32x4*)(ln_mix_g + c), sh = *(const f32x4*)(mb + c), sc = *(const f32x4*)(mb + 1024 + c); \
            *(u32x2*)(H + (size_t)(mrow) * 1024 + c) = pack4(V[j] * rstd_ * g * (sc + 1.f) + sh); } } while (0)
    { PHASE_IDS;
    const bool loc = chain_local;
    if (loc && cx == spec_cx) {
        const int rbase = (cx & 7) * 2048 + ((cx >> 3) & 7) * 256 + (cx >> 6) * 64 + wave * 8;
#pragma unroll
        for (int q = 0; q < 8; ++q) P1A_ROW(pfx[q], rbase + q);
    } else {
    const int rbase = loc ? (cx & 7) * 2048 + ((cx >> 3) & 7) * 256 + (cx >> 6) * 64 + wave * 8 : gw, rstep = loc ? 1 : NGW, ngrp = loc ? 2 : (M + 4 * NGW - 1) / (4 * NGW);
    for (int gi = 0; gi < ngrp; ++gi) { const int mrow0 = rbase + gi * 4 * rstep;
        f32x4 v[4][4];
#pragma unroll
        for (int q = 0; q < 4; ++q) { const int mrow = mrow0 + q * rstep; if (mrow < M) { const f32x4* xr = (const f32x4*)(x + (size_t)mrow * 1024) + lane;
#pragma unroll
            for (int j = 0; j < 4; ++j) v[q][j] = __builtin_nontemporal_load(xr + 64 * j); } }
#pragma unroll
        for (int q = 0; q < 4; ++q) { const int mrow = mrow0 + q * rstep; if (mrow < M) P1A_ROW(v[q], mrow); }
    }
    }
    }
    if (chain_local) team_barrier(bar); else xcd_barrier(bar);

    {
        pg8::Gemm g{H, Win_t, M, NIN, 1024, nullptr, nullptr, 0}; const int cP1 = cx; pg8::StaticOrder S; S.init(M, NIN, G, cP1);
        EpiP1 E{QLAT, KVLAT, KPE, QS, KS, VS, GA, GB, ssq_q, ssq_kv, cs, sn, b_gate};
        pg8::gemm_phase<EpiP1, true>(lds, g, S, E);
        PHASE_IDS;
        const int nwg = (M / 256) * (NIN / 256), rem = nwg % G, nlight = rem ? G - rem : G, li = rem ? cP1 - rem : cP1;
        if (li >= 0) {
            LAS float* scr = (LAS float*)(lds + wave * 16384);
            constexpr int I_W1 = 16 * 128, I_W2 = 64 * 32, NIT = I_W1 + I_W2;
            for (int it = li * NWAVES + wave; it < NIT; it += nlight * NWAVES) {
                if (it < I_W1) transpose_item<0, true>(w_ff1, 1024, 4096, W1_t, nullptr, scr, it, lane);
                else transpose_item<0, true>(w_ff2, 4096, 1024, W2_t, nullptr, scr, it - I_W1, lane);
            }
        }
    }
    if (chain_local) team_barrier(bar); else xcd_barrier(bar);

    {
        pg8::Gemm g{QLAT, Wuq_t, M, 768, 256, nullptr, nullptr, 0}; pg8::StaticOrder S; S.init(M, 768, G, cx);
        EpiQ E{QN, QP, ssq_q, cs, sn};
        pg8::gemm_phase<EpiQ, true>(lds, g, S, E);
    }
    { PHASE_IDS; const int nb2 = G > 192 ? G - 192 : G, bi = G > 192 ? cx - 192 : cx;
      if (bi >= 0) {
        LAS float* part = (LAS float*)lds;
        float shv[4][2];
#pragma unroll
        for (int b = 0; b < 4; ++b) { shv[b][0] = mod[(size_t)b * 6144 + 3 * 1024 + 128 * wave + lane]; shv[b][1] = mod[(size_t)b * 6144 + 3 * 1024 + 128 * wave + 64 + lane]; }
        for (int cb = bi; cb < 64; cb += nb2) {
            const float* wp = w_ff1 + (size_t)(128 * wave) * 4096 + cb * 64 + lane;
            float a0 = 0.f, a1 = 0.f, a2 = 0.f, a3 = 0.f;
#pragma unroll
            for (int kk = 0; kk < 128; kk += 32) {
                float wv[32];
#pragma unroll
                for (int i = 0; i < 32; ++i) wv[i] = __builtin_nontemporal_load(wp + (size_t)(kk + i) * 4096);
#pragma unroll
                for (int i = 0; i < 32; ++i) { const int hf = (kk + i) >> 6, l = (kk + i) & 63;
                    a0 += wv[i] * __builtin_bit_cast(float, __builtin_amdgcn_readlane(__builtin_bit_cast(int, shv[0][hf]), l)); a1 += wv[i] * __builtin_bit_cast(float, __builtin_amdgcn_readlane(__builtin_bit_cast(int, shv[1][hf]), l));
                    a2 += wv[i] * __builtin_bit_cast(float, __builtin_amdgcn_readlane(__builtin_bit_cast(int, shv[2][hf]), l)); a3 += wv[i] * __builtin_bit_cast(float, __builtin_amdgcn_readlane(__builtin_bit_cast(int, shv[3][hf]), l)); }
            }
            part[(wave * 4 + 0) * 64 + lane] = a0; part[(wave * 4 + 1) * 64 + lane] = a1; part[(wave * 4 + 2) * 64 + lane] = a2; part[(wave * 4 + 3) * 64 + lane] = a3;
            __syncthreads();
            if (tid < 256) { float sum = 0.f;
#pragma unroll
                for (int w = 0; w < 8; ++w) sum += part[(w * 4 + (tid >> 6)) * 64 + (tid & 63)];
                bias2[(size_t)(tid >> 6) * 4096 + cb * 64 + (tid & 63)] = sum; }
            __syncthreads();
        }
      }
    }
    {
        pg8::Gemm g{KVLAT, Wukv_t, M, 1024, 128, nullptr, nullptr, 0}; pg8::StaticOrder S; S.init(M, 1024, G, cx);
        EpiKV E{KN, VM, ssq_kv};
        pg8::gemm_phase<EpiKV, true>(lds, g, S, E);
    }
    xcd_barrier(bar);

    {
        { PHASE_IDS; LAS float* tb = (LAS float*)(lds + att::SWA_TB_OFF); for (int i = tid; i < 16 * 132; i += 512) tb[i] = tbg[i];
          LAS float* tbx = (LAS float*)(lds + att::SWA_TBX_OFF); for (int i = tid; i < 16 * 384; i += 512) { const int hh = i / 384, d = i - hh * 384 - 128; tbx[i] = (d >= 0 && d < 128) ? tbg[hh * 132 + d] : -INFINITY; } }
        __syncthreads();
        for (int mu = cx; mu < 256; mu += G) {
            const int b = (mu & 7) >> 1, j = mu & 1, r = mu >> 3, p = r & 7, u8 = 4 * (p & 1) + (r >> 3), s = 4 * j + (p >> 1);
            att::mla_unit2(b, u8, 15 - s, QN, QP, KN, KPE, VM, YMLA, lds);
            att::mla_unit2(b, u8, s, QN, QP, KN, KPE, VM, YMLA, lds);
        }
        for (int su = cx; su < 256; su += G) {
            const int b = (su & 7) >> 1, j = su & 1, r = su >> 3, p = r & 7, u8 = 4 * (p & 1) + (r >> 3), qb = pg8::pair_qb(8 * j + (p & 6) + (u8 >> 2));
            att::swa_unit(b, 2 * qb + ((u8 >> 1) & 1), u8 & 1, QS, KS, VS, YSWA, pos, sinks, lds); }
    }
    if (chain_local) pair_barrier(bar); else xcd_barrier(bar);

    {
        pg8::Gemm g{YMLA, Womla_t, M, 1024, 512, YSWA, Woswa_t, 1024}; pg8::StaticOrder S; S.init(M, 1024, G, cx, true);
        EpiMerge E{GA, GB, MERGED};
        pg8::gemm_phase<EpiMerge, true, pg8::NoTail, true>(lds, g, S, E);
    }
    if (chain_local) team_barrier(bar); else xcd_barrier(bar);

    {
        pg8::Gemm g{MERGED, Wo_t, M, 1024, 1024, nullptr, nullptr, 0}; pg8::StaticOrder S; S.init(M, 1024, G, cx, true);
        EpiX1 E{x, X1B, A2, ssq1, mod, ln_mlp_g};
        pg8::gemm_phase<EpiX1, true>(lds, g, S, E);
    }
    if (chain_local) team_barrier(bar); else xcd_barrier(bar);

    {
        pg8::Gemm g{A2, W1_t, M, DFF, 1024, nullptr, nullptr, 0}; pg8::StaticOrder S; S.init(M, DFF, G, cx, true);
        EpiFF1 E{U, ssq1, bias2};
        pg8::gemm_phase<EpiFF1, true, pg8::NoTail, false, 3>(lds, g, S, E);
    }
    if (chain_local) team_barrier(bar); else xcd_barrier(bar);

    const bool fuse_final = (M / 256) * (DM / 256) <= G;
    {
        pg8::Gemm g{U, W2_t, M, 1024, DFF, nullptr, nullptr, 0}; pg8::StaticOrder S; S.init(M, 1024, G, cx, true);
        EpiX2 E{X1B, out, ssq2, mod, fuse_final}; TailFinal T{out, ssq2, ln_final_g, bar, fuse_final, chain_local};
        pg8::gemm_phase<EpiX2, true, TailFinal, false, 3>(lds, g, S, E, T);
    }
    if (!fuse_final) {
        xcd_barrier(bar);
        PHASE_IDS;
        for (int mrow = gw; mrow < M; mrow += NGW) {
            const float rstd = __builtin_amdgcn_rsqf(ld_agent(ssq2 + mrow) * (1.f / 1024.f) + EPS);
            f32x4* xr = (f32x4*)(out + (size_t)mrow * 1024) + lane;
#pragma unroll
            for (int j = 0; j < 4; ++j) { const f32x4 g = *(const f32x4*)(ln_final_g + 4 * lane + 256 * j); xr[64 * j] = xr[64 * j] * rstd * g; }
        }
    }
}

extern "C" void kernel_launch(void* const* d_in, const int* in_sizes, int n_in, void* d_out, int out_size, void* d_ws, size_t ws_size, hipStream_t stream) {
    static int grid = 0;
    if (grid == 0) {
        if (n_in != 21 || in_sizes[0] != M * DM || out_size != M * DM || ws_size < WS_END) { fprintf(stderr, "kernel_launch: unexpected shapes (n_in %d, in0 %d, out %d, ws %zu); nothing launched\n", n_in, n_in > 0 ? in_sizes[0] : -1, out_size, ws_size); grid = -1; return; }
        int dev = 0, cus = 0, per_cu = 0;
        if (hipGetDevice(&dev) != hipSuccess || hipDeviceGetAttribute(&cus, hipDeviceAttributeMultiprocessorCount, dev) != hipSuccess) { grid = -1; return; }
        if (hipFuncSetAttribute((const void*)fwd_mega, hipFuncAttributeMaxDynamicSharedMemorySize, LDS_BYTES) != hipSuccess) { fprintf(stderr, "kernel_launch: hipFuncSetAttribute failed\n"); grid = -1; return; }
        if (hipOccupancyMaxActiveBlocksPerMultiprocessor(&per_cu, (const void*)fwd_mega, NWAVES * 64, LDS_BYTES) != hipSuccess || per_cu < 1) { fprintf(stderr, "kernel_launch: occupancy query says %d blocks per CU\n", per_cu); per_cu = 1; }
        (void)hipGetLastError();
        grid = cus;
        if (grid > 256) grid = 256;
    }
    if (grid < 0) return;
    Args a{};
    for (int i = 0; i < 21; ++i) a.in[i] = d_in[i];
    a.out = (float*)d_out; a.ws = (unsigned char*)d_ws;
    void* kargs[] = {&a};
    hipError_t e = hipLaunchCooperativeKernel((const void*)fwd_mega, dim3(grid), dim3(NWAVES * 64), kargs, LDS_BYTES, stream);
    if (e != hipSuccess) fprintf(stderr, "kernel_launch: cooperative launch failed: %s (grid %d)\n", hipGetErrorString(e), grid);
}
```

Measured before the change: 633.4 us.

## Replace row-norm atomics with LDS reductions, batch epilogue loads, restructure weight transposes

```diff
diff --git a/kernel.hip b/kernel.hip
--- a/kernel.hip
+++ b/kernel.hip
@@ -21,7 +21,7 @@
 
 constexpr size_t MiB = 1u << 20;
 constexpr size_t WS_CTL = 0, CTL_ZERO_BYTES = 1 * MiB;
-constexpr size_t CTL_SSQ_Q = 256 * 1024, CTL_SSQ_KV = 320 * 1024, CTL_SSQ1 = 384 * 1024, CTL_SSQ2 = 448 * 1024;
+constexpr size_t CTL_SSQ_Q = 256 * 1024, CTL_SSQ_KV = 320 * 1024, CTL_SSQ1 = 384 * 1024, CTL_SSQ2 = 640 * 1024;
 constexpr size_t WS_WIN = 1 * MiB;
 constexpr size_t WS_WUQ = WS_WIN + (size_t)NIN * 1024 * 2;
 constexpr size_t WS_WUKV = WS_WUQ + 768 * 256 * 2;
@@ -130,7 +130,10 @@
         const char* nA = has_next ? (const char*)g.A + (size_t)nxt.pm * tstepA : cA; const char* nB = has_next ? (const char*)g.Bt + (size_t)nxt.pn * tstepB : cB;
         for (int t = 0; t < nt; t += 2) {
             const bool last = (t == nt - 2);
-            if constexpr (TWO) { if (t == nt1) E.mid(acc, cur, wr, wc, fr, fq); }
+            if constexpr (TWO) { if (t == nt1) {
+                if constexpr (ALIGN_EPI) { if (wr == 0) PG8_BAR; }
+                E.mid(acc, cur, wr, wc, fr, fq);
+                if constexpr (ALIGN_EPI) { if (wr == 1) PG8_BAR; } } }
             const bool s1 = !TWO || (t + 1 < nt1), s2 = !TWO || last || (t + 2 < nt1);
             const char* a1 = s1 ? cA + (size_t)(t + 1) * kstepA : cA2 + (size_t)(t + 1 - nt1) * kstepA; const size_t h1 = s1 ? hstepA : hstepA2; const unsigned vA1[2] = {s1 ? voffA[0] : voffA2[0], s1 ? voffA[1] : voffA2[1]};
             const char* a2 = last ? nA : (s2 ? cA + (size_t)(t + 2) * kstepA : cA2 + (size_t)(t + 2 - nt1) * kstepA);
@@ -189,6 +192,14 @@
 __device__ __forceinline__ void unpack8(u32x4 w, f32x4& a, f32x4& b) { a = unpack4((u32x2){w.x, w.y}); b = unpack4((u32x2){w.z, w.w}); }
 __device__ __forceinline__ float sumsq8(f32x4 a, f32x4 b) { return ((a[0] * a[0] + a[1] * a[1]) + (a[2] * a[2] + a[3] * a[3])) + ((b[0] * b[0] + b[1] * b[1]) + (b[2] * b[2] + b[3] * b[3])); }
 #define FOR_BJ _Pragma("unroll") for (int bj = 0; bj < 2; ++bj)
+constexpr int RED_OFF = LDSCTL_OFF + 4096;
+__device__ __forceinline__ LAS float* red_base() { extern __shared__ __attribute__((aligned(16))) unsigned char lds_raw[]; return (LAS float*)((LAS unsigned char*)lds_raw + RED_OFF); }
+__device__ __forceinline__ void red_put(float s, int wr, int wc, int ai, int m, int fr, int fq) { if (fq == 0) red_base()[wc * 256 + wr * 64 + ai * 128 + m * 16 + fr] = s; }
+__device__ __forceinline__ void red_store(float* dst, int stride) {
+    asm volatile("s_waitcnt lgkmcnt(0)" ::: "memory"); __builtin_amdgcn_s_barrier(); asm volatile("" ::: "memory");
+    const int t = threadIdx.x;
+    if (t < 256) { const LAS float* r = red_base() + t; dst[(size_t)t * stride] = (r[0] + r[256]) + (r[512] + r[768]); }
+}
 
 struct EpiP1 {
     bf16_t *QLAT, *KVLAT, *KPE, *QS, *KS, *VS, *GA, *GB; float *ssq_q, *ssq_kv; const float *cs, *sn, *bgate;
@@ -197,13 +208,24 @@
         if (pn == 0) {
             FOR_AI_M { const int row = row0 + ai * 128 + m * 16; float s = 0.f;
                 FOR_BJ { s += sumsq8(acc[ai][bj][m][0], acc[ai][bj][m][1]); *(u32x4*)(QLAT + (size_t)row * 256 + bj * 128 + cl) = pack8(acc[ai][bj][m][0], acc[ai][bj][m][1]); }
-                s = quad_sum(s); if (fq == 0) unsafeAtomicAdd(ssq_q + row, s); }
+                s = quad_sum(s); red_put(s, wr, wc, ai, m, fr, fq); }
+            red_store(ssq_q + (size_t)u.pm * 256, 1);
         } else if (pn == 1) {
-            FOR_AI_M { const int row = row0 + ai * 128 + m * 16;
-                float s = sumsq8(acc[ai][0][m][0], acc[ai][0][m][1]); *(u32x4*)(KVLAT + (size_t)row * 128 + cl) = pack8(acc[ai][0][m][0], acc[ai][0][m][1]);
-                s = quad_sum(s); if (fq == 0) unsafeAtomicAdd(ssq_kv + row, s);
-                if (wc == 0) { const f32x4 t1 = acc[ai][1][m][0], t2 = acc[ai][1][m][1]; const f32x4 c = *(const f32x4*)(cs + (size_t)row * 16 + fq * 4), sv = *(const f32x4*)(sn + (size_t)row * 16 + fq * 4);
-                    *(u32x4*)(KPE + (size_t)row * 32 + fq * 8) = pack8(t1 * c - t2 * sv, t1 * sv + t2 * c); } }
+#pragma unroll
+            for (int ai = 0; ai < 2; ++ai) {
+                f32x4 c4[4], s4[4];
+                if (wc == 0) {
+#pragma unroll
+                    for (int m = 0; m < 4; ++m) { const int row = row0 + ai * 128 + m * 16; c4[m] = *(const f32x4*)(cs + (size_t)row * 16 + fq * 4); s4[m] = *(const f32x4*)(sn + (size_t)row * 16 + fq * 4); } }
+                asm volatile("" ::: "memory");
+#pragma unroll
+                for (int m = 0; m < 4; ++m) { const int row = row0 + ai * 128 + m * 16;
+                    float s = sumsq8(acc[ai][0][m][0], acc[ai][0][m][1]); *(u32x4*)(KVLAT + (size_t)row * 128 + cl) = pack8(acc[ai][0][m][0], acc[ai][0][m][1]);
+                    s = quad_sum(s); red_put(s, wr, wc, ai, m, fr, fq);
+                    if (wc == 0) { const f32x4 t1 = acc[ai][1][m][0], t2 = acc[ai][1][m][1]; const f32x4 c = c4[m], sv = s4[m];
+                        *(u32x4*)(KPE + (size_t)row * 32 + fq * 8) = pack8(t1 * c - t2 * sv, t1 * sv + t2 * c); } }
+                asm volatile("" ::: "memory"); }
+            red_store(ssq_kv + (size_t)u.pm * 256, 1);
         } else if (pn < 6) {
             const int cb = (pn - 2) * 256;
             FOR_AI_M { const int row = row0 + ai * 128 + m * 16;
@@ -230,14 +252,20 @@
     __device__ __forceinline__ void operator()(EPI_ARGS) const {
         const int pn = u.pn, row0 = u.pm * 256 + wr * 64 + fr, cl = wc * 32 + fq * 8;
         if (pn < 2) {
-            FOR_AI_M { const int row = row0 + ai * 128 + m * 16; const float rs = __builtin_amdgcn_rsqf(ld_agent(ssq_q + row) * (1.f / 256.f) + EPS) * C2M;
+            FOR_AI_M { const int row = row0 + ai * 128 + m * 16; const float rs = __builtin_amdgcn_rsqf(ssq_q[row] * (1.f / 256.f) + EPS) * C2M;
                 FOR_BJ *(u32x4*)(QN + (size_t)row * 512 + pn * 256 + bj * 128 + cl) = pack8(acc[ai][bj][m][0] * rs, acc[ai][bj][m][1] * rs); }
         } else {
-            FOR_AI_M { const int row = row0 + ai * 128 + m * 16; const float rs = __builtin_amdgcn_rsqf(ld_agent(ssq_q + row) * (1.f / 256.f) + EPS) * C2M;
-                const f32x4 c = *(const f32x4*)(cs + (size_t)row * 16 + fq * 4) * rs, sv = *(const f32x4*)(sn + (size_t)row * 16 + fq * 4) * rs;
-                FOR_BJ { const f32x4 t1 = acc[ai][bj][m][0], t2 = acc[ai][bj][m][1];
-                    *(u32x4*)(QP + (size_t)row * 256 + (bj * 4 + wc) * 32 + fq * 8) = pack8(t1 * c - t2 * sv, t1 * sv + t2 * c); }
-                asm volatile("" ::: "memory"); }
+#pragma unroll
+            for (int g2 = 0; g2 < 4; ++g2) { f32x4 cc[2], ss[2]; float q2[2];
+#pragma unroll
+                for (int h = 0; h < 2; ++h) { const int g = 2 * g2 + h; const int row = row0 + (g >> 2) * 128 + (g & 3) * 16; const float* p0 = ssq_q + row; const float* p1 = cs + (size_t)row * 16 + fq * 4; const float* p2 = sn + (size_t)row * 16 + fq * 4;
+                    asm volatile("global_load_dword %0, %1, off" : "=v"(q2[h]) : "v"(p0) : "memory"); asm volatile("global_load_dwordx4 %0, %1, off" : "=v"(cc[h]) : "v"(p1) : "memory"); asm volatile("global_load_dwordx4 %0, %1, off" : "=v"(ss[h]) : "v"(p2) : "memory"); }
+                asm volatile("s_waitcnt vmcnt(0)" : "+v"(q2[0]), "+v"(q2[1]), "+v"(cc[0]), "+v"(cc[1]), "+v"(ss[0]), "+v"(ss[1]) :: "memory");
+#pragma unroll
+                for (int h = 0; h < 2; ++h) { const int g = 2 * g2 + h, ai = g >> 2, m = g & 3; const int row = row0 + ai * 128 + m * 16; const float rs = __builtin_amdgcn_rsqf(q2[h] * (1.f / 256.f) + EPS) * C2M;
+                    const f32x4 c = cc[h] * rs, sv = ss[h] * rs;
+                    FOR_BJ { const f32x4 t1 = acc[ai][bj][m][0], t2 = acc[ai][bj][m][1];
+                        *(u32x4*)(QP + (size_t)row * 256 + (bj * 4 + wc) * 32 + fq * 8) = pack8(t1 * c - t2 * sv, t1 * sv + t2 * c); } } }
         }
     }
 };
@@ -245,7 +273,7 @@
     bf16_t *KN, *VM; const float* ssq_kv;
     __device__ __forceinline__ void operator()(EPI_ARGS) const {
         const int pn = u.pn, row0 = u.pm * 256 + wr * 64 + fr, cl = wc * 32 + fq * 8; bf16_t* O = (pn < 2 ? KN : VM) + (pn & 1) * 256;
-        FOR_AI_M { const int row = row0 + ai * 128 + m * 16; const float rs = __builtin_amdgcn_rsqf(ld_agent(ssq_kv + row) * (1.f / 128.f) + EPS);
+        FOR_AI_M { const int row = row0 + ai * 128 + m * 16; const float rs = __builtin_amdgcn_rsqf(ssq_kv[row] * (1.f / 128.f) + EPS);
             FOR_BJ *(u32x4*)(O + (size_t)row * 512 + bj * 128 + cl) = pack8(acc[ai][bj][m][0] * rs, acc[ai][bj][m][1] * rs); }
     }
 };
@@ -254,10 +282,13 @@
     __device__ __forceinline__ void mid(EPI_ARGS) const {
         int row0 = u.pm * 256 + wr * 64 + fr; const int c0 = u.pn * 256 + wc * 32 + fq * 8;
         asm volatile("" : "+v"(row0));
-        FOR_AI_M { const int row = row0 + ai * 128 + m * 16;
-            FOR_BJ { const size_t off = (size_t)row * 1024 + c0 + bj * 128; f32x4 r0, r1; unpack8(*(const u32x4*)(GA + off), r0, r1);
-                acc[ai][bj][m][0] *= r0; acc[ai][bj][m][1] *= r1; }
-            if (m & 1) asm volatile("" ::: "memory"); }
+#pragma unroll
+        for (int ai = 0; ai < 2; ++ai) { u32x4 g[4][2];
+#pragma unroll
+            for (int m = 0; m < 4; ++m) FOR_BJ { const bf16_t* p = GA + (size_t)(row0 + ai * 128 + m * 16) * 1024 + c0 + bj * 128; asm volatile("global_load_dwordx4 %0, %1, off" : "=v"(g[m][bj]) : "v"(p) : "memory"); }
+            asm volatile("s_waitcnt vmcnt(0)" : "+v"(g[0][0]), "+v"(g[0][1]), "+v"(g[1][0]), "+v"(g[1][1]), "+v"(g[2][0]), "+v"(g[2][1]), "+v"(g[3][0]), "+v"(g[3][1]) :: "memory");
+#pragma unroll
+            for (int m = 0; m < 4; ++m) FOR_BJ { f32x4 r0, r1; unpack8(g[m][bj], r0, r1); acc[ai][bj][m][0] *= r0; acc[ai][bj][m][1] *= r1; } }
     }
     __device__ __forceinline__ void operator()(EPI_ARGS) const {
         const int row0 = u.pm * 256 + wr * 64 + fr, c0 = u.pn * 256 + wc * 32 + fq * 8;
@@ -272,11 +303,19 @@
         const int row0 = u.pm * 256 + wr * 64 + fr, c0 = u.pn * 256 + wc * 32 + fq * 8; const float* mb = mod + (size_t)(u.pm >> 4) * 6144;
         f32x4 ga[2][2], gm[2][2];
         FOR_BJ_N { const int c = c0 + bj * 128 + n * 4; ga[bj][n] = *(const f32x4*)(mb + 2 * 1024 + c); gm[bj][n] = (*(const f32x4*)(mb + 4 * 1024 + c) + 1.f) * *(const f32x4*)(gmlp + c); }
-        FOR_AI_M { const int row = row0 + ai * 128 + m * 16; float s = 0.f;
+        f32x4 xv[2][2][2];
+#define X1_LOAD(slot, g) { const int row_ = row0 + ((g) >> 2) * 128 + ((g) & 3) * 16; FOR_BJ_N xv[slot][bj][n] = __builtin_nontemporal_load((const f32x4*)(x + (size_t)row_ * 1024 + c0 + bj * 128 + n * 4)); }
+        X1_LOAD(0, 0)
+#pragma unroll
+        for (int g = 0; g < 8; ++g) { const int ai = g >> 2, m = g & 3; const int row = row0 + ai * 128 + m * 16; float s = 0.f;
+            if (g < 7) X1_LOAD((g + 1) & 1, g + 1)
+            asm volatile("" ::: "memory");
             FOR_BJ { const size_t off = (size_t)row * 1024 + c0 + bj * 128;
-                const f32x4 v0 = __builtin_nontemporal_load((const f32x4*)(x + off)) + ga[bj][0] * acc[ai][bj][m][0], v1 = __builtin_nontemporal_load((const f32x4*)(x + off + 4)) + ga[bj][1] * acc[ai][bj][m][1];
-                s += sumsq8(v0, v1); *(u32x4*)(X1B + off) = pack8(v0, v1); *(u32x4*)(A2 + ((size_t)(u.pm * 16 + u.pn * 4 + bj * 2 + (wc >> 1)) * 256 + (row & 255)) * 64 + (wc & 1) * 32 + fq * 8) = pack8(v0 * gm[bj][0], v1 * gm[bj][1]); }
-            s = quad_sum(s); if (fq == 0) unsafeAtomicAdd(ssq1 + row, s); }
+                const f32x4 v0 = xv[g & 1][bj][0] + ga[bj][0] * acc[ai][bj][m][0], v1 = xv[g & 1][bj][1] + ga[bj][1] * acc[ai][bj][m][1];
+                s += sumsq8(v0, v1); *(u32x4*)(X1B + off) = pack8(v0, v1); *(u32x4*)(A2 + off) = pack8(v0 * gm[bj][0], v1 * gm[bj][1]); }
+            s = quad_sum(s); red_put(s, wr, wc, ai, m, fr, fq); }
+#undef X1_LOAD
+        red_store(ssq1 + (size_t)u.pm * 256 * 4 + u.pn, 4);
     }
 };
 struct EpiFF1 {
@@ -285,7 +324,10 @@
         const int row0 = u.pm * 256 + wr * 64 + fr, c0 = u.pn * 256 + wc * 32 + fq * 8; const float* bb = bias2 + (size_t)(u.pm >> 4) * 4096;
         f32x4 bv[2][2];
         FOR_BJ_N bv[bj][n] = *(const f32x4*)(bb + c0 + bj * 128 + n * 4);
-        FOR_AI_M { const int row = row0 + ai * 128 + m * 16; const float rs = __builtin_amdgcn_rsqf(ld_agent(ssq1 + row) * (1.f / 1024.f) + EPS);
+        f32x4 pq[2][4];
+        FOR_AI_M pq[ai][m] = *(const f32x4*)(ssq1 + (size_t)(row0 + ai * 128 + m * 16) * 4);
+        asm volatile("" ::: "memory");
+        FOR_AI_M { const int row = row0 + ai * 128 + m * 16; const f32x4 p4 = pq[ai][m]; const float rs = __builtin_amdgcn_rsqf(((p4[0] + p4[1]) + (p4[2] + p4[3])) * (1.f / 1024.f) + EPS);
             FOR_BJ { f32x4 v0 = acc[ai][bj][m][0] * rs + bv[bj][0], v1 = acc[ai][bj][m][1] * rs + bv[bj][1];
                 v0[0] = fmaxf(v0[0], 0.f); v0[1] = fmaxf(v0[1], 0.f); v0[2] = fmaxf(v0[2], 0.f); v0[3] = fmaxf(v0[3], 0.f); v1[0] = fmaxf(v1[0], 0.f); v1[1] = fmaxf(v1[1], 0.f); v1[2] = fmaxf(v1[2], 0.f); v1[3] = fmaxf(v1[3], 0.f);
                 *(u32x4*)(U + ((size_t)(u.pm * 64 + u.pn * 4 + bj * 2 + (wc >> 1)) * 256 + (row & 255)) * 64 + (wc & 1) * 32 + fq * 8) = pack8(v0 * v0, v1 * v1); } }
@@ -297,11 +339,25 @@
         const int row0 = u.pm * 256 + wr * 64 + fr, c0 = u.pn * 256 + wc * 32 + fq * 8; const float* mb = mod + (size_t)(u.pm >> 4) * 6144;
         f32x4 ga[2][2];
         FOR_BJ_N ga[bj][n] = *(const f32x4*)(mb + 5 * 1024 + c0 + bj * 128 + n * 4);
+        if (fuse) {
+#pragma unroll
+            for (int ai = 0; ai < 2; ++ai) { u32x4 xb[4][2];
+#pragma unroll
+                for (int m = 0; m < 4; ++m) FOR_BJ xb[m][bj] = *(const u32x4*)(X1B + (size_t)(row0 + ai * 128 + m * 16) * 1024 + c0 + bj * 128);
+#pragma unroll
+                for (int m = 0; m < 4; ++m) { float s = 0.f;
+                    FOR_BJ { f32x4 x0, x1v; unpack8(xb[m][bj], x0, x1v);
+                        const f32x4 v0 = x0 + ga[bj][0] * acc[ai][bj][m][0], v1 = x1v + ga[bj][1] * acc[ai][bj][m][1];
+                        s += sumsq8(v0, v1); acc[ai][bj][m][0] = v0; acc[ai][bj][m][1] = v1; }
+                    s = quad_sum(s); red_put(s, wr, wc, ai, m, fr, fq); } }
+        } else {
         FOR_AI_M { const int row = row0 + ai * 128 + m * 16; float s = 0.f;
             FOR_BJ { const size_t off = (size_t)row * 1024 + c0 + bj * 128; f32x4 x0, x1v; unpack8(*(const u32x4*)(X1B + off), x0, x1v);
                 const f32x4 v0 = x0 + ga[bj][0] * acc[ai][bj][m][0], v1 = x1v + ga[bj][1] * acc[ai][bj][m][1];
-                s += sumsq8(v0, v1); if (fuse) { acc[ai][bj][m][0] = v0; acc[ai][bj][m][1] = v1; } else { *(f32x4*)(X + off) = v0; *(f32x4*)(X + off + 4) = v1; } }
-            s = quad_sum(s); if (fq == 0) unsafeAtomicAdd(ssq2 + row, s); }
+                s += sumsq8(v0, v1); *(f32x4*)(X + off) = v0; *(f32x4*)(X + off + 4) = v1; }
+            s = quad_sum(s); red_put(s, wr, wc, ai, m, fr, fq); }
+        }
+        red_store(ssq2 + (size_t)u.pm * 256 * 4 + u.pn, 4);
     }
 };
 namespace att {
@@ -389,9 +445,9 @@
 
 constexpr int MLA_KB = 12288, MLA_NK = 4, MLA_NV = 4, MLA_V0 = MLA_NK * MLA_KB, MLA_LDS = MLA_V0 + MLA_NV * VB;
 __device__ __forceinline__ void mla_mask(f32x16& p0, f32x16& p1, int t, int qrow, int hi) {
-    const int kb = 64 * t + 4 * hi;
-#pragma unroll
-    for (int r = 0; r < 16; ++r) { const int kv = kb + (r & 3) + 8 * (r >> 2); if (kv > qrow) p0[r] = -INFINITY; if (kv + 32 > qrow) p1[r] = -INFINITY; }
+    int d = qrow - 64 * t - 4 * hi; asm volatile("" : "+v"(d));
+#pragma unroll
+    for (int r = 0; r < 16; ++r) { const int cr = (r & 3) + 8 * (r >> 2); p0[r] = (cr <= d) ? p0[r] : -INFINITY; p1[r] = (cr + 32 <= d) ? p1[r] : -INFINITY; }
 }
 struct St2 { float m, l; f32x16 o[2], negm; };
 __device__ __forceinline__ bf16x8 ldv2(const LAS unsigned char* p) { const s16x4 lo = vtr(p), hh = vtr(p + 512); return (bf16x8){lo[0], lo[1], lo[2], lo[3], hh[0], hh[1], hh[2], hh[3]}; }
@@ -436,120 +492,135 @@
         _Pragma("unroll") for (int r = 0; r < 16; ++r) { s0[r] -= dl; s1[r] -= dl; st.negm[r] = -st.m; }
     }
     float sum = 0.f;
-    u32x4 w0 = {0u, 0u, 0u, 0u}, w1 = w0, w2 = w0, w3 = w0;
+    unsigned pk0, pk1, pk2, pk3, pk4, pk5, pk6, pk7, pk8, pk9, pk10, pk11, pk12, pk13, pk14, pk15;
     SBAR();
     const bf16x8 fr7 = LDV(3, 1);
     if (DO_PV) st.o[0] = __builtin_amdgcn_mfma_f32_32x32x16_bf16(fr4, pin[2], st.o[0], 0, 0, 0);
-    s0[0] = __builtin_amdgcn_exp2f(s0[0]); sum += s0[0];
-    s0[1] = __builtin_amdgcn_exp2f(s0[1]); sum += s0[1];
-    asm volatile("" : "+v"(sum));
+    s0[0] = __builtin_amdgcn_exp2f(s0[0]);
+    s0[1] = __builtin_amdgcn_exp2f(s0[1]);
+    asm volatile("" : "+v"(sum), "+v"(s0[0]), "+v"(s0[1]));
     SBAR();
     const bf16x8 fr8 = LDK(0, 0);
     if (DO_PV) st.o[1] = __builtin_amdgcn_mfma_f32_32x32x16_bf16(fr5, pin[2], st.o[1], 0, 0, 0);
-    s0[2] = __builtin_amdgcn_exp2f(s0[2]); sum += s0[2];
-    s0[3] = __builtin_amdgcn_exp2f(s0[3]); sum += s0[3];
-    w0[0] = cvt_pk_bf16(s0[0], s0[1]);
-    asm volatile("" : "+v"(sum), "+v"(w0));
+    s0[2] = __builtin_amdgcn_exp2f(s0[2]);
+    s0[3] = __builtin_amdgcn_exp2f(s0[3]);
+    sum += s0[0]; sum += s0[1];
+    pk0 = cvt_pk_bf16(s0[0], s0[1]);
+    asm volatile("" : "+v"(sum), "+v"(s0[2]), "+v"(s0[3]), "+v"(pk0));
     SBAR();
     const bf16x8 fr9 = LDK(0, 1);
     if (DO_PV) st.o[0] = __builtin_amdgcn_mfma_f32_32x32x16_bf16(fr6, pin[3], st.o[0], 0, 0, 0);
-    s0[4] = __builtin_amdgcn_exp2f(s0[4]); sum += s0[4];
-    s0[5] = __builtin_amdgcn_exp2f(s0[5]); sum += s0[5];
-    w0[1] = cvt_pk_bf16(s0[2], s0[3]);
-    asm volatile("" : "+v"(sum), "+v"(w0));
+    s0[4] = __builtin_amdgcn_exp2f(s0[4]);
+    s0[5] = __builtin_amdgcn_exp2f(s0[5]);
+    sum += s0[2]; sum += s0[3];
+    pk1 = cvt_pk_bf16(s0[2], s0[3]);
+    asm volatile("" : "+v"(sum), "+v"(s0[4]), "+v"(s0[5]), "+v"(pk1));
     SBAR();
     const bf16x8 fr10 = LDK(1, 0);
     if (DO_PV) st.o[1] = __builtin_amdgcn_mfma_f32_32x32x16_bf16(fr7, pin[3], st.o[1], 0, 0, 0);
-    s0[6] = __builtin_amdgcn_exp2f(s0[6]); sum += s0[6];
-    s0[7] = __builtin_amdgcn_exp2f(s0[7]); sum += s0[7];
-    w0[2] = cvt_pk_bf16(s0[4], s0[5]);
-    asm volatile("" : "+v"(sum), "+v"(w0));
+    s0[6] = __builtin_amdgcn_exp2f(s0[6]);
+    s0[7] = __builtin_amdgcn_exp2f(s0[7]);
+    sum += s0[4]; sum += s0[5];
+    pk2 = cvt_pk_bf16(s0[4], s0[5]);
+    asm volatile("" : "+v"(sum), "+v"(s0[6]), "+v"(s0[7]), "+v"(pk2));
     SBAR();
     if (grpB) ATT_WAITBAR_N(nis);
     const bf16x8 fr11 = LDK(1, 1);
     if (DO_QK) n0 = __builtin_amdgcn_mfma_f32_32x32x16_bf16(fr8, qr[0], st.negm, 0, 0, 0);
-    s0[8] = __builtin_amdgcn_exp2f(s0[8]); sum += s0[8];
-    s0[9] = __builtin_amdgcn_exp2f(s0[9]); sum += s0[9];
-    w0[3] = cvt_pk_bf16(s0[6], s0[7]);
-    asm volatile("" : "+v"(sum), "+v"(w0));
+    s0[8] = __builtin_amdgcn_exp2f(s0[8]);
+    s0[9] = __builtin_amdgcn_exp2f(s0[9]);
+    sum += s0[6]; sum += s0[7];
+    pk3 = cvt_pk_bf16(s0[6], s0[7]);
+    asm volatile("" : "+v"(sum), "+v"(s0[8]), "+v"(s0[9]), "+v"(pk3));
     SBAR();
     const bf16x8 fr12 = LDK(2, 0);
     if (DO_QK) n1 = __builtin_amdgcn_mfma_f32_32x32x16_bf16(fr9, qr[0], st.negm, 0, 0, 0);
-    s0[10] = __builtin_amdgcn_exp2f(s0[10]); sum += s0[10];
-    s0[11] = __builtin_amdgcn_exp2f(s0[11]); sum += s0[11];
-    w1[0] = cvt_pk_bf16(s0[8], s0[9]);
-    asm volatile("" : "+v"(sum), "+v"(w1));
+    s0[10] = __builtin_amdgcn_exp2f(s0[10]);
+    s0[11] = __builtin_amdgcn_exp2f(s0[11]);
+    sum += s0[8]; sum += s0[9];
+    pk4 = cvt_pk_bf16(s0[8], s0[9]);
+    asm volatile("" : "+v"(sum), "+v"(s0[10]), "+v"(s0[11]), "+v"(pk4));
     SBAR();
     const bf16x8 fr13 = LDK(2, 1);
     if (DO_QK) n0 = __builtin_amdgcn_mfma_f32_32x32x16_bf16(fr10, qr[1], n0, 0, 0, 0);
-    s0[12] = __builtin_amdgcn_exp2f(s0[12]); sum += s0[12];
-    s0[13] = __builtin_amdgcn_exp2f(s0[13]); sum += s0[13];
-    w1[1] = cvt_pk_bf16(s0[10], s0[11]);
-    asm volatile("" : "+v"(sum), "+v"(w1));
+    s0[12] = __builtin_amdgcn_exp2f(s0[12]);
+    s0[13] = __builtin_amdgcn_exp2f(s0[13]);
+    sum += s0[10]; sum += s0[11];
+    pk5 = cvt_pk_bf16(s0[10], s0[11]);
+    asm volatile("" : "+v"(sum), "+v"(s0[12]), "+v"(s0[13]), "+v"(pk5));
     SBAR();
     const bf16x8 fr14 = LDK(3, 0);
     if (DO_QK) n1 = __builtin_amdgcn_mfma_f32_32x32x16_bf16(fr11, qr[1], n1, 0, 0, 0);
-    s0[14] = __builtin_amdgcn_exp2f(s0[14]); sum += s0[14];
-    s0[15] = __builtin_amdgcn_exp2f(s0[15]); sum += s0[15];
-    w1[2] = cvt_pk_bf16(s0[12], s0[13]);
-    asm volatile("" : "+v"(sum), "+v"(w1));
+    s0[14] = __builtin_amdgcn_exp2f(s0[14]);
+    s0[15] = __builtin_amdgcn_exp2f(s0[15]);
+    sum += s0[12]; sum += s0[13];
+    pk6 = cvt_pk_bf16(s0[12], s0[13]);
+    asm volatile("" : "+v"(sum), "+v"(s0[14]), "+v"(s0[15]), "+v"(pk6));
     SBAR();
     const bf16x8 fr15 = LDK(3, 1);
     if (DO_QK) n0 = __builtin_amdgcn_mfma_f32_32x32x16_bf16(fr12, qr[2], n0, 0, 0, 0);
-    s1[0] = __builtin_amdgcn_exp2f(s1[0]); sum += s1[0];
-    s1[1] = __builtin_amdgcn_exp2f(s1[1]); sum += s1[1];
-    w1[3] = cvt_pk_bf16(s0[14], s0[15]);
-    asm volatile("" : "+v"(sum), "+v"(w1));
+    s1[0] = __builtin_amdgcn_exp2f(s1[0]);
+    s1[1] = __builtin_amdgcn_exp2f(s1[1]);
+    sum += s0[14]; sum += s0[15];
+    pk7 = cvt_pk_bf16(s0[14], s0[15]);
+    asm volatile("" : "+v"(sum), "+v"(s1[0]), "+v"(s1[1]), "+v"(pk7));
     SBAR();
     const bf16x8 fr16 = LDK(4, 0);
     if (DO_QK) n1 = __builtin_amdgcn_mfma_f32_32x32x16_bf16(fr13, qr[2], n1, 0, 0, 0);
-    s1[2] = __builtin_amdgcn_exp2f(s1[2]); sum += s1[2];
-    s1[3] = __builtin_amdgcn_exp2f(s1[3]); sum += s1[3];
-    w2[0] = cvt_pk_bf16(s1[0], s1[1]);
-    asm volatile("" : "+v"(sum), "+v"(w2));
+    s1[2] = __builtin_amdgcn_exp2f(s1[2]);
+    s1[3] = __builtin_amdgcn_exp2f(s1[3]);
+    sum += s1[0]; sum += s1[1];
+    pk8 = cvt_pk_bf16(s1[0], s1[1]);
+    asm volatile("" : "+v"(sum), "+v"(s1[2]), "+v"(s1[3]), "+v"(pk8));
     SBAR();
     const bf16x8 fr17 = LDK(4, 1);
     if (DO_QK) n0 = __builtin_amdgcn_mfma_f32_32x32x16_bf16(fr14, qr[3], n0, 0, 0, 0);
-    s1[4] = __builtin_amdgcn_exp2f(s1[4]); sum += s1[4];
-    s1[5] = __builtin_amdgcn_exp2f(s1[5]); sum += s1[5];
-    w2[1] = cvt_pk_bf16(s1[2], s1[3]);
-    asm volatile("" : "+v"(sum), "+v"(w2));
+    s1[4] = __builtin_amdgcn_exp2f(s1[4]);
+    s1[5] = __builtin_amdgcn_exp2f(s1[5]);
+    sum += s1[2]; sum += s1[3];
+    pk9 = cvt_pk_bf16(s1[2], s1[3]);
+    asm volatile("" : "+v"(sum), "+v"(s1[4]), "+v"(s1[5]), "+v"(pk9));
     SBAR();
     const bf16x8 fr18 = LDK(5, 0);
     if (DO_QK) n1 = __builtin_amdgcn_mfma_f32_32x32x16_bf16(fr15, qr[3], n1, 0, 0, 0);
-    s1[6] = __builtin_amdgcn_exp2f(s1[6]); sum += s1[6];
-    s1[7] = __builtin_amdgcn_exp2f(s1[7]); sum += s1[7];
-    w2[2] = cvt_pk_bf16(s1[4], s1[5]);
-    asm volatile("" : "+v"(sum), "+v"(w2));
+    s1[6] = __builtin_amdgcn_exp2f(s1[6]);
+    s1[7] = __builtin_amdgcn_exp2f(s1[7]);
+    sum += s1[4]; sum += s1[5];
+    pk10 = cvt_pk_bf16(s1[4], s1[5]);
+    asm volatile("" : "+v"(sum), "+v"(s1[6]), "+v"(s1[7]), "+v"(pk10));
     SBAR();
     const bf16x8 fr19 = LDK(5, 1);
     if (DO_QK) n0 = __builtin_amdgcn_mfma_f32_32x32x16_bf16(fr16, qr[4], n0, 0, 0, 0);
-    s1[8] = __builtin_amdgcn_exp2f(s1[8]); sum += s1[8];
-    s1[9] = __builtin_amdgcn_exp2f(s1[9]); sum += s1[9];
-    w2[3] = cvt_pk_bf16(s1[6], s1[7]);
-    asm volatile("" : "+v"(sum), "+v"(w2));
+    s1[8] = __builtin_amdgcn_exp2f(s1[8]);
+    s1[9] = __builtin_amdgcn_exp2f(s1[9]);
+    sum += s1[6]; sum += s1[7];
+    pk11 = cvt_pk_bf16(s1[6], s1[7]);
+    asm volatile("" : "+v"(sum), "+v"(s1[8]), "+v"(s1[9]), "+v"(pk11));
     SBAR();
     if (DO_QK) n1 = __builtin_amdgcn_mfma_f32_32x32x16_bf16(fr17, qr[4], n1, 0, 0, 0);
-    s1[10] = __builtin_amdgcn_exp2f(s1[10]); sum += s1[10];
-    s1[11] = __builtin_amdgcn_exp2f(s1[11]); sum += s1[11];
-    w3[0] = cvt_pk_bf16(s1[8], s1[9]);
-    asm volatile("" : "+v"(sum), "+v"(w3));
+    s1[10] = __builtin_amdgcn_exp2f(s1[10]);
+    s1[11] = __builtin_amdgcn_exp2f(s1[11]);
+    sum += s1[8]; sum += s1[9];
+    pk12 = cvt_pk_bf16(s1[8], s1[9]);
+    asm volatile("" : "+v"(sum), "+v"(s1[10]), "+v"(s1[11]), "+v"(pk12));
     SBAR();
     if (DO_QK) n0 = __builtin_amdgcn_mfma_f32_32x32x16_bf16(fr18, qr[5], n0, 0, 0, 0);
-    s1[12] = __builtin_amdgcn_exp2f(s1[12]); sum += s1[12];
-    s1[13] = __builtin_amdgcn_exp2f(s1[13]); sum += s1[13];
-    w3[1] = cvt_pk_bf16(s1[10], s1[11]);
-    asm volatile("" : "+v"(sum), "+v"(w3));
+    s1[12] = __builtin_amdgcn_exp2f(s1[12]);
+    s1[13] = __builtin_amdgcn_exp2f(s1[13]);
+    sum += s1[10]; sum += s1[11];
+    pk13 = cvt_pk_bf16(s1[10], s1[11]);
+    asm volatile("" : "+v"(sum), "+v"(s1[12]), "+v"(s1[13]), "+v"(pk13));
     SBAR();
     if (DO_QK) n1 = __builtin_amdgcn_mfma_f32_32x32x16_bf16(fr19, qr[5], n1, 0, 0, 0);
-    s1[14] = __builtin_amdgcn_exp2f(s1[14]); sum += s1[14];
-    s1[15] = __builtin_amdgcn_exp2f(s1[15]); sum += s1[15];
-    w3[2] = cvt_pk_bf16(s1[12], s1[13]);
-    asm volatile("" : "+v"(sum), "+v"(w3));
-    SBAR();
-    w3[3] = cvt_pk_bf16(s1[14], s1[15]);
+    s1[14] = __builtin_amdgcn_exp2f(s1[14]);
+    s1[15] = __builtin_amdgcn_exp2f(s1[15]);
+    sum += s1[12]; sum += s1[13];
+    pk14 = cvt_pk_bf16(s1[12], s1[13]);
+    asm volatile("" : "+v"(sum), "+v"(s1[14]), "+v"(s1[15]), "+v"(pk14));
+    SBAR();
+    sum += s1[14]; sum += s1[15]; pk15 = cvt_pk_bf16(s1[14], s1[15]);
     st.l = st.l * f + sum;
-    pout[0] = __builtin_bit_cast(bf16x8, w0); pout[1] = __builtin_bit_cast(bf16x8, w1); pout[2] = __builtin_bit_cast(bf16x8, w2); pout[3] = __builtin_bit_cast(bf16x8, w3);
+    pout[0] = __builtin_bit_cast(bf16x8, (u32x4){pk0, pk1, pk2, pk3}); pout[1] = __builtin_bit_cast(bf16x8, (u32x4){pk4, pk5, pk6, pk7}); pout[2] = __builtin_bit_cast(bf16x8, (u32x4){pk8, pk9, pk10, pk11}); pout[3] = __builtin_bit_cast(bf16x8, (u32x4){pk12, pk13, pk14, pk15});
 #undef LDV
 #undef LDK
     return f;
@@ -561,8 +632,8 @@
     const bf16_t* ksrc = KN + (rb + lane) * 512 + h * 64 + wid * 8;
     const bf16_t* psrc = KPE + (rb + lane) * 32 + (wid & 3) * 8;
     const bf16_t* vsrc = VM + (rb + 16 * (wid & 3) + (lane >> 2)) * 512 + h * 64 + (wid >> 2) * 32 + (lane & 3) * 8;
-    const int npk = wid < 4 ? 2 : 1;
-#define MLA_DMA_K(t, s) do { LAS unsigned char* sl_ = shm + (s) * MLA_KB; glds16(ksrc + (size_t)(t) * 64 * 512, sl_ + wid * 1024); if (wid < 4) glds16(psrc + (size_t)(t) * 64 * 32, sl_ + (8 + wid) * 1024); } while (0)
+    constexpr int npk = 2;
+#define MLA_DMA_K(t, s) do { LAS unsigned char* sl_ = shm + (s) * MLA_KB; glds16(ksrc + (size_t)(t) * 64 * 512, sl_ + wid * 1024); glds16(psrc + (size_t)(t) * 64 * 32, sl_ + (8 + (wid & 3)) * 1024); } while (0)
 #define MLA_DMA_V(t, s) glds16(vsrc + (size_t)(t) * 64 * 512, shm + MLA_V0 + (s) * VB + wid * 1024)
     MLA_DMA_K(0, 0); MLA_DMA_K(1, 1);
     bf16x8 qr[6];
@@ -584,14 +655,25 @@
         if (i_ + 3 < NT) { MLA_DMA_K(i_ + 3, (i_ + 3) & 3); nis += npk; } \
         if (i_ + 1 < NT) { MLA_DMA_V(i_ + 1, (i_ + 1) & 3); nis += 1; } \
         if (__any(fprev != 1.f)) { _Pragma("unroll") for (int r = 0; r < 16; ++r) { st.o[0][r] *= fprev; st.o[1][r] *= fprev; } } \
-        fprev = mla_iter<PV, QK>(SC0, SC1, SN0, SN1, pb, pb, st, qr, shm + ((i_ + 1) & 3) * MLA_KB, shm + MLA_V0 + ((i_ - 1) & 3) * VB, i_ >= NT - 4, i_ == 0, grpB, nis, i_, qrow, r32, hi, lane); \
+        fprev = mla_iter<PV, QK>(SC0, SC1, SN0, SN1, pb, pb, st, qr, shm + ((i_ + 1) & 3) * MLA_KB, shm + MLA_V0 + ((i_ - 1) & 3) * VB, (i_ >= NT - 4) && ((wid >> 1) <= i_ - (NT - 4)), i_ == 0, grpB, nis, i_, qrow, r32, hi, lane);     \
         if (!grpB) ATT_WAITBAR_N(nis); } while (0)
+#define MLA_STEADY(I, SC0, SC1, SN0, SN1) do { const int i_ = (I); \
+        MLA_DMA_K(i_ + 3, (i_ + 3) & 3); MLA_DMA_V(i_ + 1, (i_ + 1) & 3); \
+        if (__any(fprev != 1.f)) { _Pragma("unroll") for (int r = 0; r < 16; ++r) { st.o[0][r] *= fprev; st.o[1][r] *= fprev; } } \
+        fprev = mla_iter<true, true>(SC0, SC1, SN0, SN1, pb, pb, st, qr, shm + ((i_ + 1) & 3) * MLA_KB, shm + MLA_V0 + ((i_ - 1) & 3) * VB, false, false, grpB, 3, i_, qrow, r32, hi, lane); \
+        if (!grpB) ATT_WAITBAR(3); } while (0)
     MLA_ITER(false, true, 0, sa0, sa1, sb0, sb1);
-    for (int i = 1; i < NT - 1; i += 2) {
+    int i = 1;
+    for (; i + 1 < NT - 4; i += 2) {
+        MLA_STEADY(i, sb0, sb1, sa0, sa1);
+        MLA_STEADY(i + 1, sa0, sa1, sb0, sb1);
+    }
+    for (; i < NT - 1; i += 2) {
         MLA_ITER(true, true, i, sb0, sb1, sa0, sa1);
         MLA_ITER(true, true, i + 1, sa0, sa1, sb0, sb1);
     }
     MLA_ITER(true, false, NT - 1, sb0, sb1, sa0, sa1);
+#undef MLA_STEADY
 #undef MLA_ITER
     if (__any(fprev != 1.f)) {
 #pragma unroll
@@ -795,11 +877,11 @@
     float* out; const float* ssq2; const float* gfin; XcdBarrier bar; bool fuse, local;
     __device__ __forceinline__ void operator()(EPI_ARGS) const {
         if (!fuse) return;
-        if (local) team_barrier(bar); else xcd_barrier(bar);
         const int row0 = u.pm * 256 + wr * 64 + fr, c0 = u.pn * 256 + wc * 32 + fq * 8;
         f32x4 gf[2][2];
         FOR_BJ_N gf[bj][n] = *(const f32x4*)(gfin + c0 + bj * 128 + n * 4);
-        FOR_AI_M { const int row = row0 + ai * 128 + m * 16; const float rs = __builtin_amdgcn_rsqf(ld_agent(ssq2 + row) * (1.f / 1024.f) + EPS);
+        if (local) team_barrier(bar); else xcd_barrier(bar);
+        FOR_AI_M { const int row = row0 + ai * 128 + m * 16; const f32x4 p4 = *(const f32x4*)(ssq2 + (size_t)row * 4); const float rs = __builtin_amdgcn_rsqf(((p4[0] + p4[1]) + (p4[2] + p4[3])) * (1.f / 1024.f) + EPS);
             FOR_BJ_N __builtin_nontemporal_store(acc[ai][bj][m][n] * rs * gf[bj][n], (f32x4*)(out + (size_t)row * 1024 + c0 + bj * 128 + n * 4)); }
     }
 };
@@ -816,22 +898,31 @@
     if (MAP == 3) { const int h = n >> 7, d = n & 127; return d < 64 ? h * 64 + d : 512 + h * 64 + (d - 64); }
     return n;
 }
-template <int MAP, bool TILED = false> __device__ __forceinline__ void transpose_item(const float* W, int K, int N, bf16_t* WT, const float* rs, LAS float* scr, int item, int lane) {
+__device__ __forceinline__ void transpose_load(const float* W, int N, int item, int lane, float (&wv)[32]) {
     const int nblk = N / 32, kb = item / nblk, nb = item % nblk, k0 = 64 * kb, n0 = 32 * nb;
-    float wv[32];
 #pragma unroll
     for (int i = 0; i < 32; ++i) wv[i] = __builtin_nontemporal_load(W + (size_t)(k0 + 2 * i + (lane >> 5)) * N + n0 + (lane & 31));
-#pragma unroll
-    for (int i = 0; i < 32; ++i) { const int kk = 2 * i + (lane >> 5); float v = wv[i]; if (rs) v *= rs[k0 + kk]; scr[kk * 33 + (lane & 31)] = v; }
+}
+template <int MAP, bool TILED = false> __device__ __forceinline__ void transpose_finish(const float (&wv)[32], int K, int N, bf16_t* WT, const float* rs, LAS float* scr, int item, int lane) {
+    const int nblk = N / 32, kb = item / nblk, nb = item % nblk, k0 = 64 * kb, n0 = 32 * nb;
+    const int c = lane & 7;
+    f32x4 r0 = {1.f, 1.f, 1.f, 1.f}, r1 = r0;
+    if (rs) { r0 = *(const f32x4*)(rs + k0 + 8 * c); r1 = *(const f32x4*)(rs + k0 + 8 * c + 4); }
+#pragma unroll
+    for (int i = 0; i < 32; ++i) { const int kk = 2 * i + (lane >> 5); scr[kk * 33 + (lane & 31)] = wv[i]; }
     asm volatile("s_waitcnt lgkmcnt(0)" ::: "memory");
-    const int c = lane & 7;
 #pragma unroll
     for (int j = 0; j < 4; ++j) { const int n = (lane >> 3) + 8 * j; const LAS float* s = scr + (8 * c) * 33 + n;
-        u32x4 o; o.x = pk2(s[0 * 33], s[1 * 33]); o.y = pk2(s[2 * 33], s[3 * 33]); o.z = pk2(s[4 * 33], s[5 * 33]); o.w = pk2(s[6 * 33], s[7 * 33]);
+        u32x4 o;
+        if (rs) { o.x = pk2(s[0 * 33] * r0[0], s[1 * 33] * r0[1]); o.y = pk2(s[2 * 33] * r0[2], s[3 * 33] * r0[3]); o.z = pk2(s[4 * 33] * r1[0], s[5 * 33] * r1[1]); o.w = pk2(s[6 * 33] * r1[2], s[7 * 33] * r1[3]); }
+        else { o.x = pk2(s[0 * 33], s[1 * 33]); o.y = pk2(s[2 * 33], s[3 * 33]); o.z = pk2(s[4 * 33], s[5 * 33]); o.w = pk2(s[6 * 33], s[7 * 33]); }
         const int nn = wmap<MAP>(n0 + n);
         if (TILED) *(u32x4*)(WT + ((size_t)((nn >> 8) * (K >> 6) + kb) * 256 + (nn & 255)) * 64 + 8 * c) = o;
         else *(u32x4*)(WT + (size_t)nn * K + k0 + 8 * c) = o; }
     asm volatile("s_waitcnt lgkmcnt(0)" ::: "memory");
+}
+template <int MAP, bool TILED = false> __device__ __forceinline__ void transpose_item(const float* W, int K, int N, bf16_t* WT, const float* rs, LAS float* scr, int item, int lane) {
+    float wv[32]; transpose_load(W, N, item, lane, wv); transpose_finish<MAP, TILED>(wv, K, N, WT, rs, scr, item, lane);
 }
 __device__ const float ROPE_INV[16] = {1.0f, 0.5623413251903491f, 0.31622776601683794f, 0.1778279410038923f, 0.1f, 0.05623413251903491f, 0.03162277660168379f, 0.01778279410038923f,
     0.01f, 0.005623413251903491f, 0.0031622776601683794f, 0.0017782794100389228f, 0.001f, 0.0005623413251903491f, 0.00031622776601683794f, 0.00017782794100389227f};
@@ -914,25 +1005,39 @@
         LAS float* scr = (LAS float*)(lds + wave * 16384);
         constexpr int I_WIN = 16 * 117, I_WUQ = 4 * 24, I_WUKV = 2 * 32;
         constexpr int NITEMS = I_WIN + I_WUQ + I_WUKV;
-        for (int it = gw; it < NITEMS; it += NGW) {
-            int r = it;
-            if (r < I_WIN) { transpose_item<1>(w_in, 1024, 3744, Win_t, nullptr, scr, r, lane); continue; } r -= I_WIN;
-            if (r < I_WUQ) { transpose_item<2>(w_uq, 256, 768, Wuq_t, g_q, scr, r, lane); continue; } r -= I_WUQ;
-            transpose_item<3>(w_ukv, 128, 1024, Wukv_t, g_kv, scr, r, lane);
+        constexpr int I_WOMLA = 8 * 32, I_WOSWA = 16 * 32, I_WO = 16 * 32, NWO = I_WOMLA + I_WOSWA + I_WO;
+#define P0_FIRST_LOAD(it_, wv_) { int r = (it_); if (r < I_WIN) transpose_load(w_in, 3744, r, lane, wv_); else if (r < I_WIN + I_WUQ) transpose_load(w_uq, 768, r - I_WIN, lane, wv_); else transpose_load(w_ukv, 1024, r - I_WIN - I_WUQ, lane, wv_); }
+#define P0_FIRST_FIN(it_, wv_) { int r = (it_); if (r < I_WIN) transpose_finish<1>(wv_, 1024, 3744, Win_t, nullptr, scr, r, lane); else if (r < I_WIN + I_WUQ) transpose_finish<2>(wv_, 256, 768, Wuq_t, g_q, scr, r - I_WIN, lane); \
+            else transpose_finish<3>(wv_, 128, 1024, Wukv_t, g_kv, scr, r - I_WIN - I_WUQ, lane); }
+#define P0_WO_SRC(r_) ((r_) < I_WOMLA ? w_o_mla : (r_) < I_WOMLA + I_WOSWA ? w_o_swa : w_o)
+#define P0_WO_LOAD(it_, wv_) { const int r = (it_); transpose_load(P0_WO_SRC(r), 1024, r < I_WOMLA ? r : r < I_WOMLA + I_WOSWA ? r - I_WOMLA : r - I_WOMLA - I_WOSWA, lane, wv_); }
+#define P0_WO_FIN(it_, wv_) { const int r = (it_); if (r < I_WOMLA) transpose_finish<0>(wv_, 512, 1024, Womla_t, nullptr, scr, r, lane); else if (r < I_WOMLA + I_WOSWA) transpose_finish<0>(wv_, 1024, 1024, Woswa_t, nullptr, scr, r - I_WOMLA, lane); \
+            else transpose_finish<0>(wv_, 1024, 1024, Wo_t, nullptr, scr, r - I_WOMLA - I_WOSWA, lane); }
+        if (G == 256 && vcu >= 192) {
+            const int i0 = gw, j0 = (vcu - 192) * NWAVES + wave, j1 = j0 + 512, j2 = j0 + 1024;
+            float wa[32], wb[32];
+            if (i0 < NITEMS) P0_FIRST_LOAD(i0, wa)
+            P0_WO_LOAD(j0, wb)
+            if (i0 < NITEMS) P0_FIRST_FIN(i0, wa)
+            P0_WO_LOAD(j1, wa)
+            P0_WO_FIN(j0, wb)
+            if (j2 < NWO) P0_WO_LOAD(j2, wb)
+            P0_WO_FIN(j1, wa)
+            if (j2 < NWO) P0_WO_FIN(j2, wb)
+        } else {
+        for (int it = gw; it < NITEMS; it += NGW) { float wa[32]; P0_FIRST_LOAD(it, wa) P0_FIRST_FIN(it, wa) }
+        { const int nfree = G > 192 ? G - 192 : G, fi = G > 192 ? vcu - 192 : vcu;
+          if (fi >= 0) { for (int it = fi * NWAVES + wave; it < NWO; it += nfree * NWAVES) { float wa[32]; P0_WO_LOAD(it, wa) P0_WO_FIN(it, wa) } } }
         }
-        { const int nfree = G > 192 ? G - 192 : G, fi = G > 192 ? vcu - 192 : vcu;
-          if (fi >= 0) { constexpr int I_WOMLA = 8 * 32, I_WOSWA = 16 * 32, I_WO = 16 * 32;
-            for (int it = fi * NWAVES + wave; it < I_WOMLA + I_WOSWA + I_WO; it += nfree * NWAVES) {
-                int r = it;
-                if (r < I_WOMLA) { transpose_item<0>(w_o_mla, 512, 1024, Womla_t, nullptr, scr, r, lane); continue; } r -= I_WOMLA;
-                if (r < I_WOSWA) { transpose_item<0>(w_o_swa, 1024, 1024, Woswa_t, nullptr, scr, r, lane); continue; } r -= I_WOSWA;
-                transpose_item<0>(w_o, 1024, 1024, Wo_t, nullptr, scr, r, lane);
-            } } }
+#undef P0_FIRST_LOAD
+#undef P0_FIRST_FIN
+#undef P0_WO_SRC
+#undef P0_WO_LOAD
+#undef P0_WO_FIN
         const int gt = vcu * 512 + tid, NGT = G * 512;
         for (int i = gt; i < 96 * 1024 / 8; i += NGT) *(u32x4*)(Win_t + (size_t)416 * 1024 + (size_t)i * 8) = (u32x4){0u, 0u, 0u, 0u};
         for (int i = gt; i < M * 16; i += NGT) { const int mrow = i >> 4, fi = i & 15; const float ang = (float)pos[mrow] * ROPE_INV[fi];
             double t = (double)ang * 0.15915494309189535; t -= floor(t); const float f = (float)t; cs[i] = __builtin_amdgcn_cosf(f); sn[i] = __builtin_amdgcn_sinf(f); }
-        for (int i = gt; i < 4 * M; i += NGT) __hip_atomic_store((unsigned*)(ws + CTL_SSQ_Q) + i, 0u, __ATOMIC_RELAXED, __HIP_MEMORY_SCOPE_AGENT);
         for (int i = gt; i < 16 * 132; i += NGT) { const int hh = i / 132, rel = i - hh * 132; int bkt = rel;
             if (rel >= 16) { const float v = __logf((float)rel * (1.f / 16.f)) * (16.f / 2.0794415416798357f); bkt = 16 + (int)v; if (bkt > 31) bkt = 31; }
             tbg[i] = rel_bias[hh * 32 + bkt] * LOG2E; }
@@ -952,8 +1057,16 @@
     const bool loc = chain_local;
     if (loc && cx == spec_cx) {
         const int rbase = (cx & 7) * 2048 + ((cx >> 3) & 7) * 256 + (cx >> 6) * 64 + wave * 8;
-#pragma unroll
-        for (int q = 0; q < 8; ++q) P1A_ROW(pfx[q], rbase + q);
+        const float* mb = mod + (size_t)(rbase >> 12) * 6144; f32x4 gs[4], sh4[4];
+#pragma unroll
+        for (int j = 0; j < 4; ++j) { const int c = 4 * lane + 256 * j; gs[j] = *(const f32x4*)(ln_mix_g + c) * (*(const f32x4*)(mb + 1024 + c) + 1.f); sh4[j] = *(const f32x4*)(mb + c); }
+#pragma unroll
+        for (int q = 0; q < 8; ++q) { float s_ = 0.f;
+#pragma unroll
+            for (int j = 0; j < 4; ++j) s_ += (pfx[q][j][0] * pfx[q][j][0] + pfx[q][j][1] * pfx[q][j][1]) + (pfx[q][j][2] * pfx[q][j][2] + pfx[q][j][3] * pfx[q][j][3]);
+            const float rstd_ = __builtin_amdgcn_rsqf(wave_sum(s_) * (1.f / 1024.f) + EPS);
+#pragma unroll
+            for (int j = 0; j < 4; ++j) *(u32x2*)(H + (size_t)(rbase + q) * 1024 + 4 * lane + 256 * j) = pack4(pfx[q][j] * rstd_ * gs[j] + sh4[j]); }
     } else {
     const int rbase = loc ? (cx & 7) * 2048 + ((cx >> 3) & 7) * 256 + (cx >> 6) * 64 + wave * 8 : gw, rstep = loc ? 1 : NGW, ngrp = loc ? 2 : (M + 4 * NGW - 1) / (4 * NGW);
     for (int gi = 0; gi < ngrp; ++gi) { const int mrow0 = rbase + gi * 4 * rstep;
@@ -979,7 +1092,7 @@
             LAS float* scr = (LAS float*)(lds + wave * 16384);
             constexpr int I_W1 = 16 * 128, I_W2 = 64 * 32, NIT = I_W1 + I_W2;
             for (int it = li * NWAVES + wave; it < NIT; it += nlight * NWAVES) {
-                if (it < I_W1) transpose_item<0, true>(w_ff1, 1024, 4096, W1_t, nullptr, scr, it, lane);
+                if (it < I_W1) transpose_item<0>(w_ff1, 1024, 4096, W1_t, nullptr, scr, it, lane);
                 else transpose_item<0, true>(w_ff2, 4096, 1024, W2_t, nullptr, scr, it - I_W1, lane);
             }
         }
@@ -1059,7 +1172,7 @@
     {
         pg8::Gemm g{A2, W1_t, M, DFF, 1024, nullptr, nullptr, 0}; pg8::StaticOrder S; S.init(M, DFF, G, cx, true);
         EpiFF1 E{U, ssq1, bias2};
-        pg8::gemm_phase<EpiFF1, true, pg8::NoTail, false, 3>(lds, g, S, E);
+        pg8::gemm_phase<EpiFF1, true>(lds, g, S, E);
     }
     if (chain_local) team_barrier(bar); else xcd_barrier(bar);
 
@@ -1073,7 +1186,7 @@
         xcd_barrier(bar);
         PHASE_IDS;
         for (int mrow = gw; mrow < M; mrow += NGW) {
-            const float rstd = __builtin_amdgcn_rsqf(ld_agent(ssq2 + mrow) * (1.f / 1024.f) + EPS);
+            const f32x4 p4 = *(const f32x4*)(ssq2 + (size_t)mrow * 4); const float rstd = __builtin_amdgcn_rsqf(((p4[0] + p4[1]) + (p4[2] + p4[3])) * (1.f / 1024.f) + EPS);
             f32x4* xr = (f32x4*)(out + (size_t)mrow * 1024) + lane;
 #pragma unroll
             for (int j = 0; j < 4; ++j) { const f32x4 g = *(const f32x4*)(ln_final_g + 4 * lane + 256 * j); xr[64 * j] = xr[64 * j] * rstd * g; }
```

After: 613.5 us. 3.1% less time.
